# Performance work log

Hardware: AMD Instinct MI355X
Metric: run time of the kernel (lower is better)

The kernel has to match this reference:

```python
"""One inference step (2 layers) of a hybrid causal decoder trunk serving a prompt group and a sample group with the same weights.

Per layer (pre-RMSNorm, plain residual adds):
  h = rmsnorm(x); one combined projection h @ w_in whose columns are partitioned into
    [S5 input u (512) | SWA q (8x64) k (2x64) v (2x64) | dilated q,k,v for 3 head groups (4x64 each) | 3 branch gates (3 x D_MODEL)]
  branch A: S5 complex-diagonal SSM (32 groups x 16 channels, 64-dim state per group), ZOH, associative scan, Re(C s)+D u, GELU-GLU
  branch B: sliding-window GQA (window 128, 8 q heads / 2 kv heads) with learned per-head attention sinks, NoPE
  branch C: dilated sliding-window attention, head groups (window,dilation) = (128,1),(512,4),(2048,16), keys gathered by stride,
            group outputs combined per position/head with weights proportional to their softmax denominators
  merged = sum_b sigmoid(gate_b) * (branch_b @ w_branch_b);  x += merged @ w_out
  x += relu(rmsnorm(x) @ w_up)^2 @ w_down
  x += sigmoid(rmsnorm(x) @ w_ple_gate) * (p[i] @ w_ple_proj)
Final RMSNorm.

Inputs: x_prompt (BATCH,SEQ,D_MODEL), x_sample (DEC_BATCH,DEC_SEQ,D_MODEL),
  cache_swa_kv (DEPTH,DEC_BATCH,min(128,PAST_LEN),2,2,64), cache_dil_d1_kv (DEPTH,DEC_BATCH,min(128,PAST_LEN),2,4,64),
  cache_dil_d4_kv (DEPTH,DEC_BATCH,min(512,PAST_LEN),2,4,64), cache_dil_d16_kv (DEPTH,DEC_BATCH,min(2048,PAST_LEN),2,4,64),
  state_ssm (DEPTH,DEC_BATCH,32,64,2) [real, imag], p_prompt (DEPTH,BATCH,SEQ,256), p_sample (DEPTH,DEC_BATCH,DEC_SEQ,256), weights.
KV buffers hold the last rows in chronological order (axis 3: 0 = key, 1 = value).

Returns (y_prompt (BATCH,SEQ,D), y_sample (DEC_BATCH,DEC_SEQ,D),
  new_swa_kv_prompt (DEPTH,BATCH,min(128,SEQ),2,2,64), new_dil_d1_kv_prompt (DEPTH,BATCH,min(128,SEQ),2,4,64),
  new_dil_d4_kv_prompt (DEPTH,BATCH,min(512,SEQ),2,4,64), new_dil_d16_kv_prompt (DEPTH,BATCH,min(2048,SEQ),2,4,64),
  new_ssm_prompt (DEPTH,BATCH,32,64,2),
  new_swa_kv_sample (DEPTH,DEC_BATCH,DEC_SEQ,2,2,64), new_dil_d1_kv_sample, new_dil_d4_kv_sample, new_dil_d16_kv_sample
  (each (DEPTH,DEC_BATCH,DEC_SEQ,2,4,64): the rows for positions PAST_LEN..PAST_LEN+DEC_SEQ-1),
  new_ssm_sample (DEPTH,DEC_BATCH,32,64,2)).
"""
import math
import jax, jax.numpy as jnp
from jax import lax
import numpy as np

D_MODEL = 1024
BATCH = 8
SEQ = 4096
DEPTH = 2
DEC_BATCH = 128
DEC_SEQ = 1
PAST_LEN = 16384

HEAD_DIM = 64
SSM_GROUP = 16
SSM_WIDTH = 512
SSM_GROUPS = SSM_WIDTH // SSM_GROUP
SSM_STATE = 64
SWA_WINDOW = 128
SWA_Q_HEADS = 8
SWA_KV_HEADS = 2
DIL_PAIRS = ((128, 1), (512, 4), (2048, 16))
DIL_HEADS = 4
BAND = 128
N_BRANCH = 3
D_FF = 4 * D_MODEL
PLE_DIM = 256
EPS = 1e-6

SWA_Q_W = SWA_Q_HEADS * HEAD_DIM
SWA_KV_W = SWA_KV_HEADS * HEAD_DIM
DIL_W = DIL_HEADS * HEAD_DIM
SPLITS = (SSM_WIDTH, SWA_Q_W, SWA_KV_W, SWA_KV_W) + (DIL_W,) * (3 * len(DIL_PAIRS)) + (D_MODEL,) * N_BRANCH
D_IN = sum(SPLITS)


def rmsnorm(x, g):
    xf = x.astype(jnp.float32)
    y = xf * lax.rsqrt(jnp.mean(xf * xf, axis=-1, keepdims=True) + EPS)
    return (y * g.astype(jnp.float32)).astype(x.dtype)


def cplx_affine_combine(e1, e2):
    a1r, a1i, b1r, b1i = e1
    a2r, a2i, b2r, b2i = e2
    return (a2r * a1r - a2i * a1i,
            a2r * a1i + a2i * a1r,
            a2r * b1r - a2i * b1i + b2r,
            a2r * b1i + a2i * b1r + b2i)


def ssm_branch(u, h0, lw):
    '''S5 layer. u (N,T,SSM_WIDTH), h0 (N,G,P,2) carried state. Returns GLU output (N,T,SSM_WIDTH), final state (N,G,P,2).'''
    n, t, _ = u.shape
    f32 = jnp.float32
    a_re, a_im = lw['a_re'].astype(f32), lw['a_im'].astype(f32)
    dt = jnp.exp(lw['log_dt'].astype(f32))[:, None]
    mag = jnp.exp(a_re * dt)
    lam_r, lam_i = mag * jnp.cos(a_im * dt), mag * jnp.sin(a_im * dt)
    den = a_re * a_re + a_im * a_im
    zr = ((lam_r - 1.0) * a_re + lam_i * a_im) / den
    zi = (lam_i * a_re - (lam_r - 1.0) * a_im) / den
    b_re, b_im = lw['b_re'].astype(f32), lw['b_im'].astype(f32)
    bb_r = zr[..., None] * b_re - zi[..., None] * b_im
    bb_i = zr[..., None] * b_im + zi[..., None] * b_re
    ug = jnp.swapaxes(u.astype(f32).reshape(n, t, SSM_GROUPS, SSM_GROUP), 0, 1)
    x_r = jnp.einsum('tngh,gph->tngp', ug, bb_r)
    x_i = jnp.einsum('tngh,gph->tngp', ug, bb_i)
    h0r, h0i = h0[..., 0].astype(f32), h0[..., 1].astype(f32)
    x_r = x_r.at[0].add(lam_r * h0r - lam_i * h0i)
    x_i = x_i.at[0].add(lam_r * h0i + lam_i * h0r)
    shape = (t, 1, SSM_GROUPS, SSM_STATE)
    _, _, s_r, s_i = lax.associative_scan(
        cplx_affine_combine,
        (jnp.broadcast_to(lam_r, shape), jnp.broadcast_to(lam_i, shape), x_r, x_i), axis=0)
    y = (jnp.einsum('tngp,ghp->tngh', s_r, lw['c_re'].astype(f32))
         - jnp.einsum('tngp,ghp->tngh', s_i, lw['c_im'].astype(f32)))
    y = y + lw['d'].astype(f32).reshape(SSM_GROUPS, SSM_GROUP) * ug
    y = jnp.swapaxes(y, 0, 1).reshape(n, t, SSM_WIDTH)
    g = jax.nn.gelu(y)
    out = g * jax.nn.sigmoid(g @ lw['w_glu'].astype(f32) + lw['b_glu'].astype(f32))
    return out.astype(u.dtype), jnp.stack([s_r[-1], s_i[-1]], axis=-1)


def banded_attention(q, k, v, sink):
    '''Causal band: query i reads keys i-BAND..i. q (N,L,Hq,dh), k/v (N,L,Hkv,dh).
    Returns out (N,L,Hq,dh) and float32 log softmax denominator (N,L,Hq).'''
    n, l, hq, dh = q.shape
    hkv = k.shape[2]
    grp = hq // hkv
    nb = -(-l // BAND)
    padw = ((0, 0), (0, nb * BAND - l), (0, 0), (0, 0))
    q, k, v = jnp.pad(q, padw), jnp.pad(k, padw), jnp.pad(v, padw)
    qb = q.reshape(n, nb, BAND, hkv, grp, dh)

    def prev_and_cur(a):
        ab = a.reshape(n, nb, BAND, hkv, dh)
        prev = jnp.concatenate([jnp.zeros_like(ab[:, :1]), ab[:, :-1]], axis=1)
        return jnp.concatenate([prev, ab], axis=2)

    kb, vb = prev_and_cur(k), prev_and_cur(v)
    s = jnp.einsum('nbqhgd,nbkhd->nbhgqk', qb, kb, preferred_element_type=jnp.float32) * (dh ** -0.5)
    qi = jnp.arange(BAND)[:, None]
    kj = jnp.arange(2 * BAND)[None, :]
    dist = qi + BAND - kj
    kpos = (jnp.arange(nb)[:, None, None] - 1) * BAND + kj[None]
    mask = ((dist >= 0) & (dist <= BAND))[None] & (kpos >= 0)
    s = jnp.where(mask[None, :, None, None], s, -jnp.inf)
    lse = jax.nn.logsumexp(s, axis=-1)
    if sink is not None:
        lse = jnp.logaddexp(lse, sink.astype(jnp.float32).reshape(hkv, grp, 1))
    p = jnp.exp(s - lse[..., None]).astype(v.dtype)
    o = jnp.einsum('nbhgqk,nbkhd->nbqhgd', p, vb).reshape(n, nb * BAND, hq, dh)[:, :l]
    lse = lse.transpose(0, 1, 4, 2, 3).reshape(n, nb * BAND, hq)[:, :l]
    return o, lse


def gathered_attention(q, k_all, v_all, idx, valid, sink):
    '''q (N,T,Hq,dh); k_all/v_all (N,L,Hkv,dh); idx/valid (T,K) gathered key rows per query.'''
    n, t, hq, dh = q.shape
    hkv = k_all.shape[2]
    grp = hq // hkv
    kg, vg = k_all[:, idx], v_all[:, idx]
    qg = q.reshape(n, t, hkv, grp, dh)
    s = jnp.einsum('nthgd,ntkhd->nthgk', qg, kg, preferred_element_type=jnp.float32) * (dh ** -0.5)
    s = jnp.where(valid[None, :, None, None, :], s, -jnp.inf)
    lse = jax.nn.logsumexp(s, axis=-1)
    if sink is not None:
        lse = jnp.logaddexp(lse, sink.astype(jnp.float32).reshape(hkv, grp))
    p = jnp.exp(s - lse[..., None]).astype(v_all.dtype)
    o = jnp.einsum('nthgk,ntkhd->nthgd', p, vg).reshape(n, t, hq, dh)
    return o, lse.reshape(n, t, hq)


def window_index(window, dilation, buf_len, n_new):
    offs = jnp.arange(window // dilation + 1) * dilation
    idx = buf_len + jnp.arange(n_new)[:, None] - offs[None, :]
    return jnp.maximum(idx, 0), idx >= 0


def to_strided(a, d):
    n, l = a.shape[:2]
    rest = a.shape[2:]
    return jnp.swapaxes(a.reshape(n, l // d, d, *rest), 1, 2).reshape(n * d, l // d, *rest)


def from_strided(a, d, n):
    ld = a.shape[1]
    rest = a.shape[2:]
    return jnp.swapaxes(a.reshape(n, d, ld, *rest), 1, 2).reshape(n, ld * d, *rest)


def token_mixer(h, lw, cache):
    '''Parallel gated branches. cache is None for the prompt group, else dict of per-sequence buffers.'''
    n, t, _ = h.shape
    z = jnp.einsum('btd,de->bte', h, lw['w_in'])
    offs = [int(o) for o in np.cumsum(SPLITS)[:-1]]
    pieces = jnp.split(z, offs, axis=-1)
    u = pieces[0]
    g_a, g_b, g_c = pieces[-N_BRANCH:]
    heads = lambda a: a.reshape(n, t, -1, HEAD_DIM)
    q_s, k_s, v_s = heads(pieces[1]), heads(pieces[2]), heads(pieces[3])

    h0 = jnp.zeros((n, SSM_GROUPS, SSM_STATE, 2), jnp.float32) if cache is None else cache['ssm']
    o_a, ssm_new = ssm_branch(u, h0, lw)

    if cache is None:
        o_b, _ = banded_attention(q_s, k_s, v_s, lw['sinks'])
        keep = min(SWA_WINDOW, t)
        swa_new = jnp.stack([k_s[:, t - keep:], v_s[:, t - keep:]], axis=2)
    else:
        buf = cache['swa']
        idx, valid = window_index(SWA_WINDOW, 1, buf.shape[1], t)
        o_b, _ = gathered_attention(q_s, jnp.concatenate([buf[:, :, 0], k_s], axis=1),
                                    jnp.concatenate([buf[:, :, 1], v_s], axis=1), idx, valid, lw['sinks'])
        swa_new = jnp.stack([k_s, v_s], axis=2)

    outs, lses, dil_new = [], [], []
    for gi, (win, dil) in enumerate(DIL_PAIRS):
        q_d, k_d, v_d = (heads(a) for a in pieces[4 + 3 * gi: 7 + 3 * gi])
        if cache is None:
            o, lse = banded_attention(to_strided(q_d, dil), to_strided(k_d, dil), to_strided(v_d, dil), None)
            o, lse = from_strided(o, dil, n), from_strided(lse, dil, n)
            keep = min(win, t)
            dil_new.append(jnp.stack([k_d[:, t - keep:], v_d[:, t - keep:]], axis=2))
        else:
            buf = cache['dil'][gi]
            idx, valid = window_index(win, dil, buf.shape[1], t)
            o, lse = gathered_attention(q_d, jnp.concatenate([buf[:, :, 0], k_d], axis=1),
                                        jnp.concatenate([buf[:, :, 1], v_d], axis=1), idx, valid, None)
            dil_new.append(jnp.stack([k_d, v_d], axis=2))
        outs.append(o)
        lses.append(lse)
    w = jax.nn.softmax(jnp.stack(lses), axis=0)[..., None]
    o_c = jnp.sum(w * jnp.stack(outs).astype(jnp.float32), axis=0).astype(h.dtype)

    y_a = o_a @ lw['w_branch_a']
    y_b = o_b.reshape(n, t, SWA_Q_W) @ lw['w_branch_b']
    y_c = o_c.reshape(n, t, DIL_W) @ lw['w_branch_c']
    merged = jax.nn.sigmoid(g_a) * y_a + jax.nn.sigmoid(g_b) * y_b + jax.nn.sigmoid(g_c) * y_c
    return merged @ lw['w_out'], (swa_new, dil_new[0], dil_new[1], dil_new[2], ssm_new)


def decoder_layer(x, p_l, lw, cache):
    mix, st = token_mixer(rmsnorm(x, lw['g_mix']), lw, cache)
    x = x + mix
    hm = rmsnorm(x, lw['g_mlp'])
    x = x + jnp.square(jax.nn.relu(hm @ lw['w_up'])) @ lw['w_down']
    gate = jax.nn.sigmoid(rmsnorm(x, lw['g_ple']) @ lw['w_ple_gate'])
    x = x + gate * (p_l @ lw['w_ple_proj'])
    return x, st


def setup_inputs(seed: int = 0) -> dict:
    key = jax.random.key(seed)
    ks = jax.random.split(key, 40)
    f32 = jnp.float32
    nrm = lambda i, shape, scale: scale * jax.random.normal(ks[i], shape, f32)
    L = DEPTH
    G, P, H = SSM_GROUPS, SSM_STATE, SSM_GROUP
    kv_shape = lambda win, nh: (L, DEC_BATCH, min(win, PAST_LEN), 2, nh, HEAD_DIM)
    return {
        'x_prompt': nrm(0, (BATCH, SEQ, D_MODEL), 1.0),
        'x_sample': nrm(1, (DEC_BATCH, DEC_SEQ, D_MODEL), 1.0),
        'cache_swa_kv': nrm(2, kv_shape(SWA_WINDOW, SWA_KV_HEADS), 1.0),
        'cache_dil_d1_kv': nrm(3, kv_shape(DIL_PAIRS[0][0], DIL_HEADS), 1.0),
        'cache_dil_d4_kv': nrm(4, kv_shape(DIL_PAIRS[1][0], DIL_HEADS), 1.0),
        'cache_dil_d16_kv': nrm(5, kv_shape(DIL_PAIRS[2][0], DIL_HEADS), 1.0),
        'state_ssm': nrm(6, (L, DEC_BATCH, G, P, 2), 0.1),
        'p_prompt': nrm(7, (L, BATCH, SEQ, PLE_DIM), 1.0),
        'p_sample': nrm(8, (L, DEC_BATCH, DEC_SEQ, PLE_DIM), 1.0),
        'w_in': nrm(9, (L, D_MODEL, D_IN), D_MODEL ** -0.5),
        'g_mix': 1.0 + nrm(10, (L, D_MODEL), 0.01),
        'ssm_a_re': -0.5 + nrm(11, (L, G, P), 0.01),
        'ssm_a_im': jnp.pi * jnp.arange(P, dtype=f32) + nrm(12, (L, G, P), 0.01),
        'ssm_log_dt': jax.random.uniform(ks[13], (L, G), f32, math.log(1e-3), math.log(1e-1)),
        'ssm_b_re': nrm(14, (L, G, P, H), (2 * H) ** -0.5),
        'ssm_b_im': nrm(15, (L, G, P, H), (2 * H) ** -0.5),
        'ssm_c_re': nrm(16, (L, G, H, P), P ** -0.5),
        'ssm_c_im': nrm(17, (L, G, H, P), P ** -0.5),
        'ssm_d': nrm(18, (L, SSM_WIDTH), 1.0),
        'w_glu': nrm(19, (L, SSM_WIDTH, SSM_WIDTH), SSM_WIDTH ** -0.5),
        'b_glu': nrm(20, (L, SSM_WIDTH), 0.01),
        'attn_sinks': nrm(21, (L, SWA_Q_HEADS), 0.5),
        'w_branch_a': nrm(22, (L, SSM_WIDTH, D_MODEL), SSM_WIDTH ** -0.5),
        'w_branch_b': nrm(23, (L, SWA_Q_W, D_MODEL), SWA_Q_W ** -0.5),
        'w_branch_c': nrm(24, (L, DIL_W, D_MODEL), DIL_W ** -0.5),
        'w_out': nrm(25, (L, D_MODEL, D_MODEL), D_MODEL ** -0.5),
        'g_mlp': 1.0 + nrm(26, (L, D_MODEL), 0.01),
        'w_up': nrm(27, (L, D_MODEL, D_FF), D_MODEL ** -0.5),
        'w_down': nrm(28, (L, D_FF, D_MODEL), D_FF ** -0.5),
        'g_ple': 1.0 + nrm(29, (L, D_MODEL), 0.01),
        'w_ple_gate': nrm(30, (L, D_MODEL, D_MODEL), D_MODEL ** -0.5),
        'w_ple_proj': nrm(31, (L, PLE_DIM, D_MODEL), PLE_DIM ** -0.5),
        'g_final': 1.0 + nrm(32, (D_MODEL,), 0.01),
    }


def reference(x_prompt, x_sample, cache_swa_kv, cache_dil_d1_kv, cache_dil_d4_kv, cache_dil_d16_kv, state_ssm,
              p_prompt, p_sample, w_in, g_mix, ssm_a_re, ssm_a_im, ssm_log_dt, ssm_b_re, ssm_b_im, ssm_c_re,
              ssm_c_im, ssm_d, w_glu, b_glu, attn_sinks, w_branch_a, w_branch_b, w_branch_c, w_out, g_mlp,
              w_up, w_down, g_ple, w_ple_gate, w_ple_proj, g_final):
    yp, ys = x_prompt, x_sample
    st_p, st_s = [], []
    for l in range(DEPTH):
        lw = {'w_in': w_in[l], 'g_mix': g_mix[l], 'a_re': ssm_a_re[l], 'a_im': ssm_a_im[l],
              'log_dt': ssm_log_dt[l], 'b_re': ssm_b_re[l], 'b_im': ssm_b_im[l], 'c_re': ssm_c_re[l],
              'c_im': ssm_c_im[l], 'd': ssm_d[l], 'w_glu': w_glu[l], 'b_glu': b_glu[l], 'sinks': attn_sinks[l],
              'w_branch_a': w_branch_a[l], 'w_branch_b': w_branch_b[l], 'w_branch_c': w_branch_c[l],
              'w_out': w_out[l], 'g_mlp': g_mlp[l], 'w_up': w_up[l], 'w_down': w_down[l], 'g_ple': g_ple[l],
              'w_ple_gate': w_ple_gate[l], 'w_ple_proj': w_ple_proj[l]}
        cache_l = {'swa': cache_swa_kv[l],
                   'dil': (cache_dil_d1_kv[l], cache_dil_d4_kv[l], cache_dil_d16_kv[l]),
                   'ssm': state_ssm[l]}
        yp, sp = decoder_layer(yp, p_prompt[l], lw, None)
        ys, ss = decoder_layer(ys, p_sample[l], lw, cache_l)
        st_p.append(sp)
        st_s.append(ss)
    yp = rmsnorm(yp, g_final)
    ys = rmsnorm(ys, g_final)
    stk = lambda sts, i: jnp.stack([s[i] for s in sts])
    return (yp, ys,
            stk(st_p, 0), stk(st_p, 1), stk(st_p, 2), stk(st_p, 3), stk(st_p, 4),
            stk(st_s, 0), stk(st_s, 1), stk(st_s, 2), stk(st_s, 3), stk(st_s, 4))
```

## Files before the change

### kernel.hip

```cpp
#include <hip/hip_runtime.h>
#include <cstdio>
#include <cstdint>

#ifndef MK_ONE_LAUNCH
#define MK_ONE_LAUNCH 1
#endif
#ifndef REPS
#define REPS 0
#endif

#define LAS __attribute__((address_space(3)))
#define GAS __attribute__((address_space(1)))
typedef unsigned short bf16_t;
typedef short bf16x8 __attribute__((ext_vector_type(8)));
typedef short s16x4 __attribute__((ext_vector_type(4)));
typedef float f32x4 __attribute__((ext_vector_type(4)));
typedef float f32x2 __attribute__((ext_vector_type(2)));
typedef float f32x16 __attribute__((ext_vector_type(16)));
typedef unsigned u32x4 __attribute__((ext_vector_type(4)));
typedef unsigned u32x2 __attribute__((ext_vector_type(2)));
typedef __bf16 bf16x2_t __attribute__((ext_vector_type(2)));

constexpr int D = 1024, NBATCH = 8, SEQ = 4096, MP = NBATCH * SEQ  , MS = 128  , MT = MP + MS, MTP = 33024;
constexpr int DIN = 6656, DFF = 4096, PLE = 256, NLAYER = 2;
constexpr int ZC_U = 0, ZC_QS = 512, ZC_KS = 1024, ZC_VS = 1152, ZC_DIL = 1280, ZC_GATE = 3584;
constexpr int OBR_LD = 1280;
constexpr int XLD = 1280;
constexpr float EPS = 1e-6f;
constexpr float LOG2E = 1.4426950408889634f, LN2 = 0.6931471805599453f;
constexpr float SCL2 = 0.125f * LOG2E;

constexpr size_t O_YP = 0, O_YS = O_YP + (size_t)MP * D, O_SWAP = O_YS + (size_t)MS * D, O_D1P = O_SWAP + 2ull * 8 * 128 * 256, O_D4P = O_D1P + 2ull * 8 * 128 * 512,
                 O_D16P = O_D4P + 2ull * 8 * 512 * 512, O_SSMP = O_D16P + 2ull * 8 * 2048 * 512, O_SWAS = O_SSMP + 2ull * 8 * 32 * 64 * 2, O_D1S = O_SWAS + 2ull * 128 * 256,
                 O_D4S = O_D1S + 2ull * 128 * 512, O_D16S = O_D4S + 2ull * 128 * 512, O_SSMS = O_D16S + 2ull * 128 * 512, O_END = O_SSMS + 2ull * 128 * 32 * 64 * 2;

constexpr size_t al(size_t x) { return (x + 4095) & ~(size_t)4095; }
constexpr size_t WS_CTL = 0, CTL_BYTES = 65536;
constexpr size_t WO_IN = 0, WO_GLU = WO_IN + (size_t)DIN * D, WO_BR = WO_GLU + 512 * 512  , WO_OUT = WO_BR + 1024 * 1280,
                 WO_UP = WO_OUT + 1024 * 1024, WO_DOWN = WO_UP + (size_t)DFF * D, WO_PGP = WO_DOWN + (size_t)D * DFF  , WL_ELEMS = WO_PGP + 1024 * 1280;
constexpr size_t WS_W = al(WS_CTL + CTL_BYTES), WL_BYTES = al(WL_ELEMS * 2);
constexpr size_t SO_KT = 0  , SO_GT = SO_KT + 32 * 4096 * 2  , SO_F = SO_GT + 32 * 16 * 16 * 128 * 2  ,
                 SO_LAM16 = SO_F + 32 * 128 * 256 * 2  , SO_LAM = SO_LAM16 + 32 * 64 * 2 * 4  , SO_BB = SO_LAM + 32 * 64 * 2 * 4  ,
                 SL_BYTES = al(SO_BB + 32 * 64 * 16 * 2 * 4);
constexpr size_t WS_SSM = WS_W + NLAYER * WL_BYTES;
constexpr size_t WS_XB0 = WS_SSM + NLAYER * SL_BYTES, XB_BYTES = al((size_t)MTP * XLD * 2);
constexpr size_t WS_XB1 = WS_XB0 + XB_BYTES;
constexpr size_t WS_SSQ0 = WS_XB1 + XB_BYTES, SSQ_BYTES = al((size_t)MTP * 16 * 4);
constexpr size_t WS_SSQ1 = WS_SSQ0 + SSQ_BYTES;
constexpr size_t WS_Z = WS_SSQ1 + SSQ_BYTES;
constexpr size_t WS_OBR = WS_Z + al((size_t)MTP * DIN * 2);
constexpr size_t WS_ODIL = WS_OBR + al((size_t)MTP * OBR_LD * 2);
constexpr size_t WS_LSE = WS_ODIL + al(3ull * MTP * 256 * 2);
constexpr size_t WS_E = WS_LSE + al(3ull * MTP * 4 * 4);
constexpr size_t WS_SIN = WS_E + al(2048ull * 32 * 128 * 4);
constexpr size_t WS_GACT = WS_SIN + al(2048ull * 32 * 128 * 2);
constexpr size_t WS_MERGED = WS_GACT + al((size_t)MTP * 512 * 2);
constexpr size_t WS_HID = WS_MERGED + al((size_t)MTP * D * 2);
constexpr size_t WS_PP = WS_HID + al((size_t)MTP * DFF * 2);
constexpr size_t WS_END = WS_PP + al((size_t)MTP * D * 2);
constexpr size_t WS_XDUM = WS_END, WS_XBDUM = WS_XDUM + al((size_t)MTP * D * 4), WS_SSQDUM = WS_XBDUM + XB_BYTES, WS_END_PROBE = WS_SSQDUM + SSQ_BYTES;

__device__ __forceinline__ float bf2f(bf16_t b) { return __uint_as_float((unsigned)b << 16); }
__device__ __forceinline__ float bflo(unsigned w) { return __uint_as_float(w << 16); }
__device__ __forceinline__ float bfhi(unsigned w) { return __uint_as_float(w & 0xffff0000u); }
__device__ __forceinline__ unsigned pk2(float lo, float hi) { f32x2 v = {lo, hi}; bf16x2_t b = __builtin_convertvector(v, bf16x2_t); return __builtin_bit_cast(unsigned, b); }
__device__ __forceinline__ bf16_t f2bf(float f) { return (bf16_t)(pk2(f, 0.f) & 0xffffu); }
__device__ __forceinline__ u32x4 pack8(f32x4 a, f32x4 b) { u32x4 w; w.x = pk2(a[0], a[1]); w.y = pk2(a[2], a[3]); w.z = pk2(b[0], b[1]); w.w = pk2(b[2], b[3]); return w; }
__device__ __forceinline__ void unpack8(u32x4 w, f32x4& a, f32x4& b) { a = (f32x4){bflo(w.x), bfhi(w.x), bflo(w.y), bfhi(w.y)}; b = (f32x4){bflo(w.z), bfhi(w.z), bflo(w.w), bfhi(w.w)}; }
__device__ __forceinline__ float sigmoidf_(float x) { return __builtin_amdgcn_rcpf(1.f + __builtin_amdgcn_exp2f(-LOG2E * x)); }
__device__ __forceinline__ float gelu_tanh(float x) { const float u = 0.7978845608028654f * (x + 0.044715f * x * x * x); return x * __builtin_amdgcn_rcpf(1.f + __builtin_amdgcn_exp2f(-2.f * LOG2E * u)); }
__device__ __forceinline__ float wave_sum(float v) {
#pragma unroll
    for (int o = 1; o < 64; o <<= 1) v += __shfl_xor(v, o);
    return v;
}
#define LDS_WAIT() asm volatile("s_waitcnt lgkmcnt(0)" ::: "memory")
#define VM_WAIT() asm volatile("s_waitcnt vmcnt(0)" ::: "memory")

namespace pg8 {
constexpr int BM = 256, BK = 64, HALF = 128, HTB = HALF * BK * 2, STAGE_BYTES = 8 * HTB, NXCD = 8, WGM = 4;
__host__ __device__ __forceinline__ int lds_byte(int r, int c) { const int st = (r >> 4) * 2 + (c >> 5), rr = r & 15, cc = c & 31, ob = rr * 64 + cc * 2; return st * 1024 + (ob ^ (((ob >> 9) & 1) << 5)); }
__host__ __device__ __forceinline__ void stage_rc(int b, int& R, int& C) { const int st = b / 1024, sb = b % 1024, swz = sb ^ (((sb >> 9) & 1) << 5); R = (st >> 1) * 16 + swz / 64; C = (st & 1) * 32 + (swz % 64) / 2; }
__host__ __device__ __forceinline__ int perm32(int rho) { const int n = rho >> 4, i = rho & 15; return 8 * (i >> 2) + 4 * n + (i & 3); }
struct Unit { int pm, pn; };
struct Gemm { const bf16_t* A; const bf16_t* Bt; int M, N, K, lda, ldb; };
struct StaticOrder {
    int nM, nN, nwg, G, c;
    __host__ __device__ void init(int M, int N, int G_, int c_) { nM = M / BM; nN = N / BM; nwg = nM * nN; G = G_; c = c_; }
    __host__ __device__ bool next(int i, Unit& u) const {
        const long L = (long)i * G + c; if (L >= nwg) return false;
        int wgid = (int)L; { const int q = nwg / NXCD, r = nwg % NXCD, xcd = wgid % NXCD, off = wgid / NXCD; wgid = (xcd < r ? xcd * (q + 1) : r * (q + 1) + (xcd - r) * q) + off; }
        const int nig = WGM * nN, gid = wgid / nig, fm = gid * WGM, gsz = (nM - fm) < WGM ? (nM - fm) : WGM;
        u.pm = fm + ((wgid % nig) % gsz); u.pn = (wgid % nig) / gsz; return true;
    }
    __device__ __forceinline__ void a_ready(const Unit&) const {}
    __device__ __forceinline__ void done(const Unit&) const {}
};

template <class Epi, class Sched, bool ALIGN_EPI = false, bool SP2 = false>
__device__ __forceinline__ void gemm_phase(LAS unsigned char* lds, const Gemm g, const Sched& S, const Epi& E) {
    int tid_ = threadIdx.x; asm volatile("" : "+v"(tid_));
    const int tid = tid_, wid = __builtin_amdgcn_readfirstlane(tid >> 6), lane = tid & 63, wr = wid >> 2, wc = wid & 3, fr = lane & 15, fq = lane >> 4;
    const int K = g.K, nt = K / BK, lda = g.lda, ldb = g.ldb;
    unsigned voffA[2], voffB[2];
#pragma unroll
    for (int i = 0; i < 2; ++i) { int R, C; stage_rc(tid * 16 + i * 8192, R, C); const int Rb = Epi::PERM ? ((R & ~31) + perm32(R & 31)) : R;
        voffA[i] = (unsigned)(R * lda + C) * 2u; voffB[i] = (unsigned)(Rb * ldb + C) * 2u; }
    const size_t kstep = (size_t)(BK * 2);
    const size_t hstepA = (size_t)HALF * lda * 2, hstepB = (size_t)HALF * ldb * 2;
    const size_t tstepA = 2 * hstepA, tstepB = 2 * hstepB;
    const unsigned ldsw = (unsigned)wid * 1024u;
    const int aoff = lds_byte(wr * 64 + fr, fq * 8), boff = lds_byte(wc * 32 + fr, fq * 8);
#define PG8_SA(b, h) (((b) * 2 + (h)) * HTB)
#define PG8_SB(b, h) ((4 + (b) * 2 + (h)) * HTB)
#define PG8_STAGE(bufoff, gbase, voff) do { _Pragma("unroll") for (int _i = 0; _i < 2; ++_i) \
        __builtin_amdgcn_global_load_lds((const unsigned*)((const char*)(gbase) + (voff)[_i]), (LAS unsigned*)(lds + (bufoff) + ldsw + _i * 8192), 16, 0, 0); } while (0)
#define PG8_LDA(dst, b, h) do { _Pragma("unroll") for (int m = 0; m < 4; ++m) _Pragma("unroll") for (int k = 0; k < 2; ++k) dst[m][k] = *(const LAS bf16x8*)(lds + PG8_SA(b, h) + aoff + m * 2048 + k * 1024); } while (0)
#define PG8_LDB(dst, b, h) do { _Pragma("unroll") for (int n = 0; n < 2; ++n) _Pragma("unroll") for (int k = 0; k < 2; ++k) dst[n][k] = *(const LAS bf16x8*)(lds + PG8_SB(b, h) + boff + n * 2048 + k * 1024); } while (0)
#define PG8_MMA(ai, bj, At, Bt) do { __builtin_amdgcn_s_setprio(1); _Pragma("unroll") for (int m = 0; m < 4; ++m) _Pragma("unroll") for (int n = 0; n < 2; ++n) _Pragma("unroll") for (int k = 0; k < 2; ++k) \
        acc[ai][bj][m][n] = __builtin_amdgcn_mfma_f32_16x16x32_bf16(Bt[n][k], At[m][k], acc[ai][bj][m][n], 0, 0, 0); __builtin_amdgcn_s_setprio(0); } while (0)
#define PG8_WAIT_V(n) asm volatile("s_waitcnt vmcnt(" #n ")" ::: "memory")
#define PG8_WAIT_L(n) asm volatile("s_waitcnt lgkmcnt(" #n ")" ::: "memory")
#define PG8_BAR __builtin_amdgcn_s_barrier()
#define PG8_SCHED __builtin_amdgcn_sched_barrier(0)
    Unit cur, nxt; int ui = 0;
    if (!S.next(0, cur)) return;
    f32x4 acc[2][2][4][2];
#pragma unroll
    for (int a = 0; a < 2; ++a)
#pragma unroll
        for (int b = 0; b < 2; ++b)
#pragma unroll
            for (int m = 0; m < 4; ++m)
#pragma unroll
                for (int n = 0; n < 2; ++n) acc[a][b][m][n] = (f32x4){0.f, 0.f, 0.f, 0.f};
    bf16x8 At[4][2], B0[2][2], B1[2][2];
    const char* cA = (const char*)g.A + (size_t)cur.pm * tstepA; const char* cB = (const char*)g.Bt + (size_t)cur.pn * tstepB;
    S.a_ready(cur);
    if constexpr (SP2) {
        PG8_STAGE(PG8_SB(0, 0), cB, voffB); PG8_STAGE(PG8_SB(0, 1), cB + hstepB, voffB); PG8_STAGE(PG8_SA(0, 0), cA, voffA); PG8_STAGE(PG8_SA(0, 1), cA + hstepA, voffA);
        if (wr == 1) PG8_BAR;
        PG8_WAIT_V(2); PG8_BAR;
        PG8_STAGE(PG8_SB(1, 0), cB + kstep, voffB); PG8_STAGE(PG8_SA(1, 0), cA + kstep, voffA); PG8_STAGE(PG8_SB(1, 1), cB + hstepB + kstep, voffB);
        PG8_WAIT_V(6); PG8_BAR;
    } else {
        PG8_STAGE(PG8_SB(0, 0), cB, voffB); PG8_STAGE(PG8_SA(0, 0), cA, voffA); PG8_STAGE(PG8_SB(0, 1), cB + hstepB, voffB); PG8_STAGE(PG8_SA(0, 1), cA + hstepA, voffA);
        if (wr == 1) PG8_BAR;
        PG8_WAIT_V(4); PG8_BAR;
        PG8_STAGE(PG8_SB(1, 0), cB + kstep, voffB); PG8_STAGE(PG8_SA(1, 0), cA + kstep, voffA); PG8_STAGE(PG8_SB(1, 1), cB + hstepB + kstep, voffB);
        PG8_WAIT_V(6); PG8_BAR;
    }
    for (;;) {
        const bool has_next = S.next(ui + 1, nxt);
        const char* nA = has_next ? (const char*)g.A + (size_t)nxt.pm * tstepA : cA; const char* nB = has_next ? (const char*)g.Bt + (size_t)nxt.pn * tstepB : cB;
        for (int t = 0; t < nt; t += 2) {
            if constexpr (Epi::FLUSH) { if (E.is_flush(t)) { if constexpr (ALIGN_EPI) { if (wr == 0) PG8_BAR; }
                Unit uu = cur; { int oz = 0; asm volatile("" : "+s"(oz)); uu.pm += oz; }
                E.flush(acc, uu, t, wr, wc, fr, fq);
                if constexpr (!Epi::KEEP) {
#pragma unroll
                for (int a = 0; a < 2; ++a)
#pragma unroll
                    for (int b = 0; b < 2; ++b)
#pragma unroll
                        for (int m = 0; m < 4; ++m)
#pragma unroll
                            for (int n = 0; n < 2; ++n) acc[a][b][m][n] = (f32x4){0.f, 0.f, 0.f, 0.f}; }
                if constexpr (ALIGN_EPI) { if (wr == 1) PG8_BAR; } } }
            const bool last = (t == nt - 2);
            const char* a1 = cA + (size_t)(t + 1) * kstep;
            const char* a2 = last ? nA : cA + (size_t)(t + 2) * kstep; const char* b2 = last ? nB : cB + (size_t)(t + 2) * kstep;
            const char* a3 = a2 + kstep; const char* b3 = b2 + kstep;
            if (last && has_next) S.a_ready(nxt);
            if constexpr (SP2) {
            PG8_LDB(B0, 0, 0); PG8_LDB(B1, 0, 1); PG8_SCHED; PG8_LDA(At, 0, 0); PG8_STAGE(PG8_SA(1, 1), a1 + hstepA, voffA);
            PG8_WAIT_V(8); PG8_WAIT_L(0); PG8_BAR; PG8_MMA(0, 0, At, B0); PG8_MMA(0, 1, At, B1); PG8_BAR; PG8_SCHED;
            PG8_LDA(At, 0, 1); PG8_STAGE(PG8_SB(0, 0), b2, voffB); PG8_STAGE(PG8_SB(0, 1), b2 + hstepB, voffB); PG8_STAGE(PG8_SA(0, 0), a2, voffA);
            PG8_WAIT_V(8); PG8_WAIT_L(0); PG8_BAR; PG8_MMA(1, 0, At, B0); PG8_MMA(1, 1, At, B1); PG8_BAR; PG8_SCHED;
            PG8_LDB(B0, 1, 0); PG8_LDB(B1, 1, 1); PG8_SCHED; PG8_LDA(At, 1, 0); PG8_STAGE(PG8_SA(0, 1), a2 + hstepA, voffA);
            PG8_WAIT_V(8); PG8_WAIT_L(0); PG8_BAR; PG8_MMA(0, 0, At, B0); PG8_MMA(0, 1, At, B1); PG8_BAR; PG8_SCHED;
            PG8_LDA(At, 1, 1); PG8_STAGE(PG8_SB(1, 0), b3, voffB); PG8_STAGE(PG8_SB(1, 1), b3 + hstepB, voffB); PG8_STAGE(PG8_SA(1, 0), a3, voffA);
            PG8_WAIT_V(8); PG8_WAIT_L(0); PG8_BAR; PG8_MMA(1, 0, At, B0); PG8_MMA(1, 1, At, B1); PG8_BAR; PG8_SCHED;
            } else {
            PG8_LDB(B0, 0, 0); PG8_SCHED; PG8_LDA(At, 0, 0); PG8_STAGE(PG8_SA(1, 1), a1 + hstepA, voffA);
            PG8_WAIT_L(8); PG8_BAR; PG8_WAIT_L(0); PG8_MMA(0, 0, At, B0); PG8_BAR; PG8_SCHED;
            PG8_LDB(B1, 0, 1); PG8_STAGE(PG8_SB(0, 0), b2, voffB);
            PG8_BAR; PG8_WAIT_L(0); PG8_MMA(0, 1, At, B1); PG8_BAR;
            PG8_LDA(At, 0, 1); PG8_STAGE(PG8_SA(0, 0), a2, voffA);
            PG8_BAR; PG8_WAIT_L(0); PG8_MMA(1, 0, At, B0); PG8_BAR; PG8_SCHED;
            PG8_STAGE(PG8_SB(0, 1), b2 + hstepB, voffB);
            PG8_WAIT_V(6); PG8_BAR; PG8_MMA(1, 1, At, B1); PG8_BAR;
            PG8_LDB(B0, 1, 0); PG8_SCHED; PG8_LDA(At, 1, 0); PG8_STAGE(PG8_SA(0, 1), a2 + hstepA, voffA);
            PG8_WAIT_L(8); PG8_BAR; PG8_WAIT_L(0); PG8_MMA(0, 0, At, B0); PG8_BAR; PG8_SCHED;
            PG8_LDB(B1, 1, 1); PG8_STAGE(PG8_SB(1, 0), b3, voffB);
            PG8_BAR; PG8_WAIT_L(0); PG8_MMA(0, 1, At, B1); PG8_BAR;
            PG8_LDA(At, 1, 1); PG8_STAGE(PG8_SA(1, 0), a3, voffA);
            PG8_BAR; PG8_WAIT_L(0); PG8_MMA(1, 0, At, B0); PG8_BAR; PG8_SCHED;
            PG8_STAGE(PG8_SB(1, 1), b3 + hstepB, voffB);
            PG8_WAIT_V(6); PG8_BAR; PG8_MMA(1, 1, At, B1); PG8_BAR;
            }
        }
        if constexpr (ALIGN_EPI) { if (wr == 0) PG8_BAR; }
        E(acc, cur, wr, wc, fr, fq); S.done(cur);
        if (!has_next) break;
#pragma unroll
        for (int a = 0; a < 2; ++a)
#pragma unroll
            for (int b = 0; b < 2; ++b)
#pragma unroll
                for (int m = 0; m < 4; ++m)
#pragma unroll
                    for (int n = 0; n < 2; ++n) acc[a][b][m][n] = (f32x4){0.f, 0.f, 0.f, 0.f};
        cur = nxt; cA = nA; cB = nB; ++ui;
        if constexpr (ALIGN_EPI) { if (wr == 1) PG8_BAR; }
    }
    PG8_WAIT_V(0);
    if constexpr (!ALIGN_EPI) { if (wr == 0) PG8_BAR; }
    PG8_BAR;
#undef PG8_SA
#undef PG8_SB
#undef PG8_STAGE
#undef PG8_LDA
#undef PG8_LDB
#undef PG8_MMA
#undef PG8_WAIT_V
#undef PG8_WAIT_L
#undef PG8_BAR
#undef PG8_SCHED
}
}

__device__ __forceinline__ float row_rstd(const float* ssq, int row, int fq) {
    const f32x4 p = *(const f32x4*)(ssq + (size_t)row * 16 + 4 * fq);
    float s = (p[0] + p[1]) + (p[2] + p[3]);
    s += __shfl_xor(s, 16); s += __shfl_xor(s, 32);
    return rsqrtf(s * (1.f / D) + EPS);
}
struct FWin { static constexpr bool FLUSH = false, KEEP = false; const float* ssq; bf16_t* z;
    __device__ __forceinline__ float ctx(int row, int fq) const { return row_rstd(ssq, row, fq); }
    __device__ __forceinline__ void operator()(int row, int col, float rs, f32x4 v0, f32x4 v1) const { __builtin_nontemporal_store(pack8(v0 * rs, v1 * rs), (u32x4*)(z + (size_t)row * DIN + col)); } };
struct FGlu { static constexpr bool FLUSH = false, KEEP = false; const bf16_t* gact; const float* bias; bf16_t* obr;
    __device__ __forceinline__ float ctx(int, int) const { return 0.f; }
    __device__ __forceinline__ void operator()(int row, int col, float, f32x4 v0, f32x4 v1) const {
        f32x4 g0, g1; unpack8(*(const u32x4*)(gact + (size_t)row * 512 + col), g0, g1);
        const f32x4 b0 = *(const f32x4*)(bias + col), b1 = *(const f32x4*)(bias + col + 4);
#pragma unroll
        for (int i = 0; i < 4; ++i) { g0[i] *= sigmoidf_(v0[i] + b0[i]); g1[i] *= sigmoidf_(v1[i] + b1[i]); }
        *(u32x4*)(obr + (size_t)row * OBR_LD + col) = pack8(g0, g1); } };
template <bool FIRST> struct FBranch { static constexpr bool FLUSH = false, KEEP = false; const bf16_t* zgate; bf16_t* merged;
    __device__ __forceinline__ float ctx(int, int) const { return 0.f; }
    __device__ __forceinline__ void operator()(int row, int col, float, f32x4 v0, f32x4 v1) const {
        f32x4 g0, g1; unpack8(*(const u32x4*)(zgate + (size_t)row * DIN + col), g0, g1);
        f32x4 m0 = {0.f, 0.f, 0.f, 0.f}, m1 = {0.f, 0.f, 0.f, 0.f};
        if (!FIRST) unpack8(*(const u32x4*)(merged + (size_t)row * D + col), m0, m1);
#pragma unroll
        for (int i = 0; i < 4; ++i) { m0[i] += sigmoidf_(g0[i]) * v0[i]; m1[i] += sigmoidf_(g1[i]) * v1[i]; }
        *(u32x4*)(merged + (size_t)row * D + col) = pack8(m0, m1); } };
struct FUp { static constexpr bool FLUSH = false, KEEP = false; const float* ssq; bf16_t* hid;
    __device__ __forceinline__ float ctx(int row, int fq) const { return row_rstd(ssq, row, fq); }
    __device__ __forceinline__ void operator()(int row, int col, float rs, f32x4 v0, f32x4 v1) const {
#pragma unroll
        for (int i = 0; i < 4; ++i) { float a = fmaxf(v0[i] * rs, 0.f), b = fmaxf(v1[i] * rs, 0.f); v0[i] = a * a; v1[i] = b * b; }
        __builtin_nontemporal_store(pack8(v0, v1), (u32x4*)(hid + (size_t)row * DFF + col)); } };
struct FPp { static constexpr bool FLUSH = false, KEEP = false; bf16_t* pp;
    __device__ __forceinline__ float ctx(int, int) const { return 0.f; }
    __device__ __forceinline__ void operator()(int row, int col, float, f32x4 v0, f32x4 v1) const { *(u32x4*)(pp + (size_t)row * D + col) = pack8(v0, v1); } };
__device__ __forceinline__ float sig_ratio(float gn, float gd) {
    gn = __builtin_amdgcn_fmed3f(gn, -30.f, 30.f); gd = __builtin_amdgcn_fmed3f(gd, -30.f, 30.f);
    return (1.f + __builtin_amdgcn_exp2f(-LOG2E * gd)) * __builtin_amdgcn_rcpf(1.f + __builtin_amdgcn_exp2f(-LOG2E * gn)); }
struct FBr { static constexpr bool FLUSH = true, KEEP = true; const bf16_t* z; bf16_t* merged;
    __device__ __forceinline__ float ctx(int, int) const { return 0.f; }
    __device__ __forceinline__ bool is_flush(int t) const { return t == 8 || t == 16; }
    __device__ __forceinline__ void flush(int t, int row, int col, float, f32x4& v0, f32x4& v1) const {
        const int gc = (t == 8) ? ZC_GATE : ZC_GATE + 1024;
        f32x4 n0, n1, d0, d1; unpack8(__builtin_nontemporal_load((const u32x4*)(z + (size_t)row * DIN + gc + col)), n0, n1); unpack8(*(const u32x4*)(z + (size_t)row * DIN + gc + 1024 + col), d0, d1);
#pragma unroll
        for (int i = 0; i < 4; ++i) { v0[i] *= sig_ratio(n0[i], d0[i]); v1[i] *= sig_ratio(n1[i], d1[i]); } }
    __device__ __forceinline__ void operator()(int row, int col, float, f32x4 v0, f32x4 v1) const {
        f32x4 g0, g1; unpack8(__builtin_nontemporal_load((const u32x4*)(z + (size_t)row * DIN + ZC_GATE + 2048 + col)), g0, g1);
#pragma unroll
        for (int i = 0; i < 4; ++i) { v0[i] *= sigmoidf_(g0[i]); v1[i] *= sigmoidf_(g1[i]); }
        *(u32x4*)(merged + (size_t)row * D + col) = pack8(v0, v1); } };
__device__ __forceinline__ float sumsq8(f32x4 a, f32x4 b) { return ((a[0] * a[0] + a[1] * a[1]) + (a[2] * a[2] + a[3] * a[3])) + ((b[0] * b[0] + b[1] * b[1]) + (b[2] * b[2] + b[3] * b[3])); }
struct FRes { static constexpr bool FLUSH = false, KEEP = false; const bf16_t* xin; bf16_t* xout;
    __device__ __forceinline__ float ctx(int, int) const { return 0.f; }
    __device__ __forceinline__ float operator()(int row, int col, float, f32x4 v0, f32x4 v1) const {
        f32x4 x0, x1; unpack8(*(const u32x4*)(xin + (size_t)row * XLD + col), x0, x1); x0 += v0; x1 += v1;
        *(u32x4*)(xout + (size_t)row * XLD + col) = pack8(x0, x1); return sumsq8(x0, x1); } };
struct FPg { static constexpr bool FLUSH = false, KEEP = false; const float* ssq; const bf16_t* pp; const bf16_t* xin; bf16_t* xout;
    __device__ __forceinline__ float ctx(int row, int fq) const { return row_rstd(ssq, row, fq); }
    __device__ __forceinline__ float operator()(int row, int col, float rs, f32x4 v0, f32x4 v1) const {
        f32x4 p0, p1, x0, x1; unpack8(*(const u32x4*)(pp + (size_t)row * D + col), p0, p1); unpack8(*(const u32x4*)(xin + (size_t)row * XLD + col), x0, x1);
#pragma unroll
        for (int i = 0; i < 4; ++i) { x0[i] += sigmoidf_(v0[i] * rs) * p0[i]; x1[i] += sigmoidf_(v1[i] * rs) * p1[i]; }
        *(u32x4*)(xout + (size_t)row * XLD + col) = pack8(x0, x1); return sumsq8(x0, x1); } };
struct FPgBig { static constexpr bool FLUSH = true, KEEP = false; const float* ssq; bf16_t* gb; const bf16_t* xin; bf16_t* xout;
    __device__ __forceinline__ float ctx(int row, int fq) const { return row_rstd(ssq, row, fq); }
    __device__ __forceinline__ bool is_flush(int t) const { return t == 16; }
    __device__ __forceinline__ void flush(int, int row, int col, float rs, f32x4& a0, f32x4& a1) const { f32x4 v0 = a0, v1 = a1;
#pragma unroll
        for (int i = 0; i < 4; ++i) { v0[i] = sigmoidf_(v0[i] * rs); v1[i] = sigmoidf_(v1[i] * rs); }
        *(u32x4*)(gb + (size_t)row * D + col) = pack8(v0, v1); }
    __device__ __forceinline__ float operator()(int row, int col, float, f32x4 v0, f32x4 v1) const {
        f32x4 g0, g1, x0, x1; unpack8(*(const u32x4*)(gb + (size_t)row * D + col), g0, g1); unpack8(*(const u32x4*)(xin + (size_t)row * XLD + col), x0, x1);
        x0 += g0 * v0; x1 += g1 * v1;
        *(u32x4*)(xout + (size_t)row * XLD + col) = pack8(x0, x1); return sumsq8(x0, x1); } };

template <class F> struct EpiP { static constexpr bool PERM = true, FLUSH = F::FLUSH, KEEP = F::KEEP; F f;
    template <bool FL, class ACC> __device__ __forceinline__ void run(ACC& acc, const pg8::Unit& u, int t, int wr, int wc, int fr, int fq) const {
#pragma unroll
        for (int ai = 0; ai < 2; ++ai)
#pragma unroll
            for (int m = 0; m < 4; ++m) { const int row = u.pm * 256 + ai * 128 + wr * 64 + m * 16 + fr; const float c = f.ctx(row, fq);
#pragma unroll
                for (int bj = 0; bj < 2; ++bj) { const int col = u.pn * 256 + bj * 128 + wc * 32 + 8 * fq;
                    if constexpr (FL) f.flush(t, row, col, c, acc[ai][bj][m][0], acc[ai][bj][m][1]); else f(row, col, c, acc[ai][bj][m][0], acc[ai][bj][m][1]); }
                if (m == 3) asm volatile("" ::: "memory"); } }
    __device__ __forceinline__ void operator()(const f32x4 (&acc)[2][2][4][2], const pg8::Unit& u, int wr, int wc, int fr, int fq) const { run<false>(acc, u, 0, wr, wc, fr, fq); }
    __device__ __forceinline__ bool is_flush(int t) const { return f.is_flush(t); }
    __device__ __forceinline__ void flush(f32x4 (&acc)[2][2][4][2], const pg8::Unit& u, int t, int wr, int wc, int fr, int fq) const { run<true>(acc, u, t, wr, wc, fr, fq); } };
template <class F> struct EpiR { static constexpr bool PERM = true, FLUSH = F::FLUSH, KEEP = F::KEEP; F f; float* ssq_out;
    template <bool FL, class ACC> __device__ __forceinline__ void run(ACC& acc, const pg8::Unit& u, int t, int wr, int wc, int fr, int fq) const {
#pragma unroll
        for (int ai = 0; ai < 2; ++ai)
#pragma unroll
            for (int m = 0; m < 4; ++m) { const int row = u.pm * 256 + ai * 128 + wr * 64 + m * 16 + fr; const float c = f.ctx(row, fq); float sq = 0.f;
#pragma unroll
                for (int bj = 0; bj < 2; ++bj) { const int col = u.pn * 256 + bj * 128 + wc * 32 + 8 * fq;
                    if constexpr (FL) f.flush(t, row, col, c, acc[ai][bj][m][0], acc[ai][bj][m][1]); else sq += f(row, col, c, acc[ai][bj][m][0], acc[ai][bj][m][1]); }
                if constexpr (!FL) { sq += __shfl_xor(sq, 16); sq += __shfl_xor(sq, 32);
                    if (fq == 0) ssq_out[(size_t)row * 16 + u.pn * 4 + wc] = sq; }
                if (m == 3) asm volatile("" ::: "memory"); } }
    __device__ __forceinline__ void operator()(const f32x4 (&acc)[2][2][4][2], const pg8::Unit& u, int wr, int wc, int fr, int fq) const { run<false>(acc, u, 0, wr, wc, fr, fq); }
    __device__ __forceinline__ bool is_flush(int t) const { return f.is_flush(t); }
    __device__ __forceinline__ void flush(f32x4 (&acc)[2][2][4][2], const pg8::Unit& u, int t, int wr, int wc, int fr, int fq) const { run<true>(acc, u, t, wr, wc, fr, fq); } };

template <bool RES, class F>
__device__ __forceinline__ void skinny_gemm(LAS unsigned char* lds, const bf16_t* A, int lda, const bf16_t* Bt, int ldb, int N, int K, const F& f, float* ssq_out, bool idem = false) {
    int tid_ = threadIdx.x; asm volatile("" : "+v"(tid_));
    const int tid = tid_, wid = __builtin_amdgcn_readfirstlane(tid >> 6), lane = tid & 63, fr = lane & 15, fq = lane >> 4;
    const int nunits = 8 * (N / 64), G = gridDim.x, kw = K / 8;
    LAS f32x4* part = (LAS f32x4*)lds;
    for (int rs = 0; rs < ((REPS && idem) ? 2 : 1); ++rs)
    for (int u = blockIdx.x; u < nunits; u += G) {
        const int rt = u & 7, cg = u >> 3, row0 = MP + 16 * rt, col0 = 64 * cg;
        const bf16_t* ap = A + (size_t)(row0 + fr) * lda + wid * kw + 8 * fq;
        const bf16_t* bp[4];
#pragma unroll
        for (int n = 0; n < 4; ++n) bp[n] = Bt + (size_t)(col0 + 32 * (n >> 1) + 8 * (fr >> 2) + 4 * (n & 1) + (fr & 3)) * ldb + wid * kw + 8 * fq;
        f32x4 acc[4];
#pragma unroll
        for (int n = 0; n < 4; ++n) acc[n] = (f32x4){0.f, 0.f, 0.f, 0.f};
#pragma unroll 4
        for (int k = 0; k < kw; k += 32) { const bf16x8 a = *(const bf16x8*)(ap + k);
#pragma unroll
            for (int n = 0; n < 4; ++n) acc[n] = __builtin_amdgcn_mfma_f32_16x16x32_bf16(*(const bf16x8*)(bp[n] + k), a, acc[n], 0, 0, 0); }
#pragma unroll
        for (int n = 0; n < 4; ++n) part[(wid * 4 + n) * 64 + lane] = acc[n];
        __syncthreads();
        if (wid == 0) {
#pragma unroll
            for (int n = 0; n < 4; ++n) { f32x4 s = part[n * 64 + lane];
#pragma unroll
                for (int w = 1; w < 8; ++w) s += part[(w * 4 + n) * 64 + lane];
                acc[n] = s; }
            const int row = row0 + fr; const float c = f.ctx(row, fq);
            if constexpr (RES) { float sq = 0.f;
#pragma unroll
                for (int gq = 0; gq < 2; ++gq) sq += f(row, col0 + 32 * gq + 8 * fq, c, acc[2 * gq], acc[2 * gq + 1]);
                sq += __shfl_xor(sq, 16); sq += __shfl_xor(sq, 32);
                if (fq == 0) ssq_out[(size_t)row * 16 + cg] = sq;
            } else {
#pragma unroll
                for (int gq = 0; gq < 2; ++gq) f(row, col0 + 32 * gq + 8 * fq, c, acc[2 * gq], acc[2 * gq + 1]);
            }
        }
        __syncthreads();
    }
}

__device__ __forceinline__ void attn_unit(const bf16_t* z, long rowbase, int dstride, int qt, int qcol, int kcol, int vcol, bf16_t* obase, int ldo, float* lsep,
                                          bool has_sink, float sink2, LAS unsigned char* wl, int lane) {
    const int r32 = lane & 31, hi = lane >> 5;
    const float NEG = -__builtin_inff();
    bf16x8 qf[4], kf[5][4];
    { const bf16_t* zq = z + (size_t)(rowbase + (long)(32 * qt + r32) * dstride) * DIN + qcol + 8 * hi;
#pragma unroll
      for (int s = 0; s < 4; ++s) qf[s] = *(const bf16x8*)(zq + 16 * s); }
#pragma unroll
    for (int j = 0; j < 5; ++j) { const int kt = (qt - 4 + j) < 0 ? 0 : (qt - 4 + j);
        const bf16_t* zk = z + (size_t)(rowbase + (long)(32 * kt + r32) * dstride) * DIN + kcol + 8 * hi;
#pragma unroll
        for (int s = 0; s < 4; ++s) kf[j][s] = *(const bf16x8*)(zk + 16 * s); }
    f32x16 S[5];
#pragma unroll
    for (int j = 0; j < 5; ++j) { f32x16 acc;
#pragma unroll
        for (int r = 0; r < 16; ++r) acc[r] = 0.f;
#pragma unroll
        for (int s = 0; s < 4; ++s) acc = __builtin_amdgcn_mfma_f32_32x32x16_bf16(kf[j][s], qf[s], acc, 0, 0, 0);
        S[j] = acc; }
    u32x4 vr[3][4];
    const bf16_t* zv = z + (size_t)(rowbase + (long)(lane >> 3) * dstride) * DIN + vcol + 8 * (lane & 7);
#define LOADV(j) do { const int kt_ = (qt - 4 + (j)) < 0 ? 0 : (qt - 4 + (j)); _Pragma("unroll") for (int i = 0; i < 4; ++i) vr[(j) % 3][i] = *(const u32x4*)(zv + (size_t)((long)(32 * kt_ + 8 * i) * dstride) * DIN); } while (0)
    LOADV(0); LOADV(1); LOADV(2);
    float m = NEG;
#pragma unroll
    for (int j = 0; j < 5; ++j) { const bool tv = (qt - 4 + j) >= 0;
#pragma unroll
        for (int r = 0; r < 16; ++r) { const int kk = (r & 3) + 8 * (r >> 2) + 4 * hi; float v = S[j][r];
            if (j == 0) v = (kk < r32) ? NEG : v;
            if (j == 4) v = (kk > r32) ? NEG : v;
            if (j < 4) v = tv ? v : NEG;
            S[j][r] = v; m = fmaxf(m, v); } }
    m = fmaxf(m, __shfl_xor(m, 32));
    float m2 = m * SCL2;
    if (has_sink) m2 = fmaxf(m2, sink2);
    float l = 0.f;
#pragma unroll
    for (int j = 0; j < 5; ++j)
#pragma unroll
        for (int r = 0; r < 16; ++r) { const float p = __builtin_amdgcn_exp2f(__builtin_fmaf(S[j][r], SCL2, -m2)); S[j][r] = p; l += p; }
    l += __shfl_xor(l, 32);
    if (has_sink) l += __builtin_amdgcn_exp2f(sink2 - m2);
    const float inv = 1.f / l;
    f32x16 O0, O1;
#pragma unroll
    for (int r = 0; r < 16; ++r) { O0[r] = 0.f; O1[r] = 0.f; }
    const int q4 = (lane & 15) >> 2, p4 = lane & 3, blk = (lane >> 4) & 1;
    const LAS unsigned char* trb = wl + (4 * hi + q4) * 144 + (16 * blk + 4 * p4) * 2;
#pragma unroll
    for (int j = 0; j < 5; ++j) {
#pragma unroll
        for (int i = 0; i < 4; ++i) { const int c = lane + 64 * i, key = c >> 3, cc = c & 7; *(LAS u32x4*)(wl + key * 144 + cc * 16) = vr[j % 3][i]; }
        if (j < 2) LOADV(j + 3);
#pragma unroll
        for (int s2 = 0; s2 < 2; ++s2) {
            u32x4 pw; pw.x = pk2(S[j][8 * s2 + 0] * inv, S[j][8 * s2 + 1] * inv); pw.y = pk2(S[j][8 * s2 + 2] * inv, S[j][8 * s2 + 3] * inv);
            pw.z = pk2(S[j][8 * s2 + 4] * inv, S[j][8 * s2 + 5] * inv); pw.w = pk2(S[j][8 * s2 + 6] * inv, S[j][8 * s2 + 7] * inv);
            const bf16x8 pa = __builtin_bit_cast(bf16x8, pw);
#pragma unroll
            for (int dh = 0; dh < 2; ++dh) {
                const s16x4 lo = __builtin_bit_cast(s16x4, __builtin_amdgcn_ds_read_tr16_b64_v4i16((LAS s16x4*)(trb + (16 * s2) * 144 + 64 * dh)));
                const s16x4 hh = __builtin_bit_cast(s16x4, __builtin_amdgcn_ds_read_tr16_b64_v4i16((LAS s16x4*)(trb + (16 * s2 + 8) * 144 + 64 * dh)));
                const bf16x8 vb = __builtin_shufflevector(lo, hh, 0, 1, 2, 3, 4, 5, 6, 7);
                if (dh == 0) O0 = __builtin_amdgcn_mfma_f32_32x32x16_bf16(pa, vb, O0, 0, 0, 0);
                else         O1 = __builtin_amdgcn_mfma_f32_32x32x16_bf16(pa, vb, O1, 0, 0, 0);
            }
        }
    }
#pragma unroll
    for (int r = 0; r < 16; ++r) { const int q = (r & 3) + 8 * (r >> 2) + 4 * hi;
        *(LAS bf16_t*)(wl + q * 144 + r32 * 2) = f2bf(O0[r]); *(LAS bf16_t*)(wl + q * 144 + 64 + r32 * 2) = f2bf(O1[r]); }
#pragma unroll
    for (int i = 0; i < 4; ++i) { const int c = lane + 64 * i, q = c >> 3, cc = c & 7;
        const u32x4 v = *(const LAS u32x4*)(wl + q * 144 + cc * 16);
        *(u32x4*)(obase + (size_t)(rowbase + (long)(32 * qt + q) * dstride) * ldo + 8 * cc) = v; }
    if (lsep && hi == 0) lsep[(size_t)(rowbase + (long)(32 * qt + r32) * dstride) * 4] = (m2 + __builtin_amdgcn_logf(l)) * LN2;
#undef LOADV
}

__device__ __forceinline__ void skinny_branches(LAS unsigned char* lds, const bf16_t* A  , const bf16_t* Bt  , const bf16_t* z, bf16_t* merged, int wave_) {
    int tid_ = threadIdx.x; asm volatile("" : "+v"(tid_)); (void)wave_;
    const int wid = __builtin_amdgcn_readfirstlane(tid_ >> 6), lane = tid_ & 63, fr = lane & 15, fq = lane >> 4;
    const int br = wid < 3 ? 0 : (wid < 6 ? 1 : 2), wi = wid - (br == 0 ? 0 : br == 1 ? 3 : 6);
    const int s0 = br == 2 ? 32 + 4 * wi : 16 * br + (wi == 0 ? 0 : wi == 1 ? 6 : 11), s1 = br == 2 ? s0 + 4 : 16 * br + (wi == 0 ? 6 : wi == 1 ? 11 : 16);
    LAS f32x4* part = (LAS f32x4*)lds;
    const int G = gridDim.x;
    for (int u = blockIdx.x; u < 8 * (D / 64); u += G) {
        const int rt = u & 7, cg = u >> 3, row0 = MP + 16 * rt, col0 = 64 * cg;
        const bf16_t* ap = A + (size_t)(row0 + fr) * OBR_LD + 8 * fq;
        const bf16_t* bp[4];
#pragma unroll
        for (int n = 0; n < 4; ++n) bp[n] = Bt + (size_t)(col0 + 32 * (n >> 1) + 8 * (fr >> 2) + 4 * (n & 1) + (fr & 3)) * 1280 + 8 * fq;
        f32x4 acc[4];
#pragma unroll
        for (int n = 0; n < 4; ++n) acc[n] = (f32x4){0.f, 0.f, 0.f, 0.f};
#pragma unroll 6
        for (int st = s0; st < s1; ++st) { const bf16x8 a = *(const bf16x8*)(ap + 32 * st);
#pragma unroll
            for (int n = 0; n < 4; ++n) acc[n] = __builtin_amdgcn_mfma_f32_16x16x32_bf16(*(const bf16x8*)(bp[n] + 32 * st), a, acc[n], 0, 0, 0); }
#pragma unroll
        for (int n = 0; n < 4; ++n) part[(wid * 4 + n) * 64 + lane] = acc[n];
        __syncthreads();
        if (wid == 0) { const int row = row0 + fr;
#pragma unroll
            for (int gq = 0; gq < 2; ++gq) { const int col = col0 + 32 * gq + 8 * fq; f32x4 m0 = {0.f, 0.f, 0.f, 0.f}, m1 = m0;
#pragma unroll
                for (int b3 = 0; b3 < 3; ++b3) { const int w0 = b3 == 0 ? 0 : b3 == 1 ? 3 : 6, nw = b3 == 2 ? 2 : 3;
                    f32x4 s0v = part[(w0 * 4 + 2 * gq) * 64 + lane], s1v = part[(w0 * 4 + 2 * gq + 1) * 64 + lane];
#pragma unroll
                    for (int w = 1; w < 3; ++w) if (w < nw) { s0v += part[((w0 + w) * 4 + 2 * gq) * 64 + lane]; s1v += part[((w0 + w) * 4 + 2 * gq + 1) * 64 + lane]; }
                    f32x4 g0, g1; unpack8(*(const u32x4*)(z + (size_t)row * DIN + ZC_GATE + 1024 * b3 + col), g0, g1);
#pragma unroll
                    for (int i = 0; i < 4; ++i) { m0[i] += sigmoidf_(g0[i]) * s0v[i]; m1[i] += sigmoidf_(g1[i]) * s1v[i]; } }
                *(u32x4*)(merged + (size_t)row * D + col) = pack8(m0, m1); }
        }
        __syncthreads();
    }
}

__device__ __forceinline__ void skinny_ple(LAS unsigned char* lds, const bf16_t* A  , const bf16_t* Bt  , const float* ssq, bf16_t* xout, float* ssq_out) {
    int tid_ = threadIdx.x; asm volatile("" : "+v"(tid_));
    const int wid = __builtin_amdgcn_readfirstlane(tid_ >> 6), lane = tid_ & 63, fr = lane & 15, fq = lane >> 4;
    const int s0 = wid < 4 ? 5 * wid : (wid < 7 ? 20 + 4 * (wid - 4) : 32), s1 = wid < 4 ? s0 + 5 : (wid < 7 ? s0 + 4 : 40);
    LAS f32x4* part = (LAS f32x4*)lds;
    const int G = gridDim.x;
    for (int u = blockIdx.x; u < 8 * (D / 64); u += G) {
        const int rt = u & 7, cg = u >> 3, row0 = MP + 16 * rt, col0 = 64 * cg;
        const bf16_t* ap = A + (size_t)(row0 + fr) * XLD + 8 * fq;
        const bf16_t* bp[4];
#pragma unroll
        for (int n = 0; n < 4; ++n) bp[n] = Bt + (size_t)(col0 + 32 * (n >> 1) + 8 * (fr >> 2) + 4 * (n & 1) + (fr & 3)) * 1280 + 8 * fq;
        f32x4 acc[4];
#pragma unroll
        for (int n = 0; n < 4; ++n) acc[n] = (f32x4){0.f, 0.f, 0.f, 0.f};
#pragma unroll 8
        for (int st = s0; st < s1; ++st) { const bf16x8 a = *(const bf16x8*)(ap + 32 * st);
#pragma unroll
            for (int n = 0; n < 4; ++n) acc[n] = __builtin_amdgcn_mfma_f32_16x16x32_bf16(*(const bf16x8*)(bp[n] + 32 * st), a, acc[n], 0, 0, 0); }
#pragma unroll
        for (int n = 0; n < 4; ++n) part[(wid * 4 + n) * 64 + lane] = acc[n];
        __syncthreads();
        if (wid == 0) { const int row = row0 + fr; const float rs = row_rstd(ssq, row, fq); float sq = 0.f;
#pragma unroll
            for (int gq = 0; gq < 2; ++gq) { const int col = col0 + 32 * gq + 8 * fq;
                f32x4 g0 = part[(2 * gq) * 64 + lane], g1 = part[(2 * gq + 1) * 64 + lane];
#pragma unroll
                for (int w = 1; w < 7; ++w) { g0 += part[(w * 4 + 2 * gq) * 64 + lane]; g1 += part[(w * 4 + 2 * gq + 1) * 64 + lane]; }
                const f32x4 p0 = part[(7 * 4 + 2 * gq) * 64 + lane], p1 = part[(7 * 4 + 2 * gq + 1) * 64 + lane];
                f32x4 x0, x1; unpack8(*(const u32x4*)(A + (size_t)row * XLD + col), x0, x1);
#pragma unroll
                for (int i = 0; i < 4; ++i) { x0[i] += sigmoidf_(g0[i] * rs) * p0[i]; x1[i] += sigmoidf_(g1[i] * rs) * p1[i]; }
                *(u32x4*)(xout + (size_t)row * XLD + col) = pack8(x0, x1); sq += sumsq8(x0, x1); }
            sq += __shfl_xor(sq, 16); sq += __shfl_xor(sq, 32);
            if (fq == 0) ssq_out[(size_t)row * 16 + cg] = sq;
        }
        __syncthreads();
    }
}

struct AttnD { long rowbase; int dstride, qt0, qcol, kcol, vcol, ldo; bf16_t* obase; float* lsep; bool has_sink; float sink2; };
constexpr int ATT_V_OFF = 12 * 4608;
__device__ __forceinline__ AttnD attn_decode(int u, int hh, bf16_t* obr, bf16_t* odil, float* lse, const float* sinks) {
    AttnD d;
    if (u < 256) { const int blk = u & 15, kvh = (u >> 4) & 1, b = u >> 5, h = 4 * kvh + hh;
        d.rowbase = (long)b * SEQ; d.dstride = 1; d.qt0 = 8 * blk; d.qcol = ZC_QS + 64 * h; d.kcol = ZC_KS + 64 * kvh; d.vcol = ZC_VS + 64 * kvh;
        d.obase = obr + 512 + 64 * h; d.ldo = OBR_LD; d.lsep = nullptr; d.has_sink = true; d.sink2 = sinks[h] * LOG2E;
    } else { const int v = u - 256, gi = v >> 9, w = v & 511, blk16 = w & 15, h = (w >> 4) & 3, b = w >> 6, sh = 2 * gi, bps = 16 >> sh, r = blk16 / bps, blk = blk16 % bps, cb = ZC_DIL + 768 * gi;
        d.rowbase = (long)b * SEQ + r; d.dstride = 1 << sh; d.qt0 = 8 * blk; d.qcol = cb + 64 * h; d.kcol = cb + 256 + 64 * h; d.vcol = cb + 512 + 64 * h;
        d.obase = odil + (size_t)gi * MTP * 256 + 64 * h; d.ldo = 256; d.lsep = lse + (size_t)gi * MTP * 4 + h; d.has_sink = false; d.sink2 = 0.f; }
    return d;
}
__device__ __forceinline__ void attn_issue(const AttnD& d, const bf16_t* z, u32x4 (&pf)[12], bf16x8 (&qf)[4], int tid, int wave, int lane, int mode) {
    const int within = tid & 255, row = within >> 3, cc = within & 7, t0 = tid >> 8;
    if (mode == 2)
#pragma unroll
    for (int i = 0; i < 12; ++i) { const int tile = 2 * (i % 6) + t0; int kt = d.qt0 - 4 + tile; kt = kt < 0 ? 0 : kt;
        pf[i] = *(const u32x4*)(z + (size_t)(d.rowbase + (long)(32 * kt + row) * d.dstride) * DIN + (i < 6 ? d.kcol : d.vcol) + 8 * cc); }
    const int r32 = lane & 31, hi = lane >> 5;
    const bf16_t* zq = z + (size_t)(d.rowbase + (long)(32 * (d.qt0 + wave) + r32) * d.dstride) * DIN + d.qcol + 8 * hi;
#pragma unroll
    for (int s = 0; s < 4; ++s) qf[s] = *(const bf16x8*)(zq + 16 * s);
}
__device__ __forceinline__ void attn_stage(LAS unsigned char* lds, const u32x4 (&pf)[12], int tid) {
    const int within = tid & 255, row = within >> 3, cc = within & 7, t0 = tid >> 8;
#pragma unroll
    for (int i = 0; i < 12; ++i) { const int tile = 2 * (i % 6) + t0; *(LAS u32x4*)(lds + (i < 6 ? 0 : ATT_V_OFF) + tile * 4608 + row * 144 + cc * 16) = pf[i]; }
}
__device__ __forceinline__ void attn_wg_compute(const AttnD& d, const bf16x8 (&qf)[4], LAS unsigned char* lds, int wave, int lane, int mode, const AttnD& dn, const bf16_t* z, u32x4 (&pf)[12], bf16x8 (&qn)[4], int tid) {
    const int r32 = lane & 31, hi = lane >> 5, qt = d.qt0 + wave;
    const float NEG = -__builtin_inff();
    if (mode) attn_issue(dn, z, pf, qn, tid, wave, lane, mode);
    __builtin_amdgcn_sched_barrier(0);
    f32x16 S[5];
    const LAS unsigned char* kb = lds + wave * 4608 + r32 * 144 + 16 * hi;
#pragma unroll
    for (int j = 0; j < 5; ++j) { f32x16 acc;
#pragma unroll
        for (int r = 0; r < 16; ++r) acc[r] = 0.f;
#pragma unroll
        for (int s = 0; s < 4; ++s) acc = __builtin_amdgcn_mfma_f32_32x32x16_bf16(*(const LAS bf16x8*)(kb + j * 4608 + 32 * s), qf[s], acc, 0, 0, 0);
        S[j] = acc; }
    float m = NEG;
#pragma unroll
    for (int j = 0; j < 5; ++j) { const bool tv = (qt - 4 + j) >= 0;
#pragma unroll
        for (int r = 0; r < 16; ++r) { const int kk = (r & 3) + 8 * (r >> 2) + 4 * hi; float v = S[j][r];
            if (j == 0) v = (kk < r32) ? NEG : v;
            if (j == 4) v = (kk > r32) ? NEG : v;
            if (j < 4) v = tv ? v : NEG;
            S[j][r] = v; m = fmaxf(m, v); } }
    m = fmaxf(m, __shfl_xor(m, 32));
    float m2 = m * SCL2;
    if (d.has_sink) m2 = fmaxf(m2, d.sink2);
    u32x4 PW[5][2]; float l = 0.f;
#pragma unroll
    for (int j = 0; j < 5; ++j)
#pragma unroll
        for (int s2 = 0; s2 < 2; ++s2) { float p[8];
#pragma unroll
            for (int i = 0; i < 8; ++i) { p[i] = __builtin_amdgcn_exp2f(__builtin_fmaf(S[j][8 * s2 + i], SCL2, -m2)); l += p[i]; }
            PW[j][s2].x = pk2(p[0], p[1]); PW[j][s2].y = pk2(p[2], p[3]); PW[j][s2].z = pk2(p[4], p[5]); PW[j][s2].w = pk2(p[6], p[7]); }
    l += __shfl_xor(l, 32);
    if (d.has_sink) l += __builtin_amdgcn_exp2f(d.sink2 - m2);
    const float inv = __builtin_amdgcn_rcpf(l);
    LAS float* iscr = (LAS float*)(lds + 2 * ATT_V_OFF) + wave * 32;
    if (hi == 0) iscr[r32] = inv;
    f32x16 O0, O1;
#pragma unroll
    for (int r = 0; r < 16; ++r) { O0[r] = 0.f; O1[r] = 0.f; }
    const int q4 = (lane & 15) >> 2, p4 = lane & 3, blk = (lane >> 4) & 1;
    const LAS unsigned char* trb = lds + ATT_V_OFF + wave * 4608 + (4 * hi + q4) * 144 + (16 * blk + 4 * p4) * 2;
#pragma unroll
    for (int j = 0; j < 5; ++j) {
#pragma unroll
        for (int s2 = 0; s2 < 2; ++s2) {
            const bf16x8 pa = __builtin_bit_cast(bf16x8, PW[j][s2]);
#pragma unroll
            for (int dh = 0; dh < 2; ++dh) {
                const s16x4 lo = __builtin_bit_cast(s16x4, __builtin_amdgcn_ds_read_tr16_b64_v4i16((LAS s16x4*)(trb + j * 4608 + (16 * s2) * 144 + 64 * dh)));
                const s16x4 hh = __builtin_bit_cast(s16x4, __builtin_amdgcn_ds_read_tr16_b64_v4i16((LAS s16x4*)(trb + j * 4608 + (16 * s2 + 8) * 144 + 64 * dh)));
                const bf16x8 vb = __builtin_shufflevector(lo, hh, 0, 1, 2, 3, 4, 5, 6, 7);
                if (dh == 0) O0 = __builtin_amdgcn_mfma_f32_32x32x16_bf16(pa, vb, O0, 0, 0, 0);
                else         O1 = __builtin_amdgcn_mfma_f32_32x32x16_bf16(pa, vb, O1, 0, 0, 0);
            }
        }
    }
    bf16_t* ob = d.obase + (size_t)(d.rowbase + (long)(32 * qt + 4 * hi) * d.dstride) * d.ldo + r32;
#pragma unroll
    for (int g4 = 0; g4 < 4; ++g4) { const f32x4 iv = *(const LAS f32x4*)(iscr + 8 * g4 + 4 * hi);
#pragma unroll
        for (int i = 0; i < 4; ++i) { const int r = 4 * g4 + i, q = 8 * g4 + i; bf16_t* p = ob + (size_t)((long)q * d.dstride) * d.ldo; p[0] = f2bf(O0[r] * iv[i]); p[32] = f2bf(O1[r] * iv[i]); } }
    if (d.lsep && hi == 0) d.lsep[(size_t)(d.rowbase + (long)(32 * qt + r32) * d.dstride) * 4] = (m2 + __builtin_amdgcn_logf(l)) * LN2;
}

__device__ __forceinline__ void attn_phase_wg(const bf16_t* z, bf16_t* obr, bf16_t* odil, float* lse, const float* sinks, LAS unsigned char* lds, int bx, int G) {
    int tid_ = threadIdx.x; asm volatile("" : "+v"(tid_));
    const int tid = tid_, lane = tid & 63, wave = __builtin_amdgcn_readfirstlane(tid >> 6);
    u32x4 pf[12]; bf16x8 qf[4], qn[4];
    constexpr int NU = 256 + 1536;
    int u = (G % 8 == 0) ? (bx % 8) * 32 + (bx / 8) % 32 + (bx / 256) * 256 : bx;
    if (u < NU) { const AttnD d0 = attn_decode(u, 0, obr, odil, lse, sinks); attn_issue(d0, z, pf, qn, tid, wave, lane, 2); }
    for (; u < NU; u += G) {
        asm volatile("s_waitcnt lgkmcnt(0)\n\ts_barrier" ::: "memory");
        attn_stage(lds, pf, tid);
        asm volatile("s_waitcnt lgkmcnt(0)\n\ts_barrier" ::: "memory");
        const int nh = (u < 256) ? 4 : 1; const bool has_next = u + G < NU;
        for (int hh = 0; hh < nh; ++hh) {
            const AttnD d = attn_decode(u, hh, obr, odil, lse, sinks);
#pragma unroll
            for (int s = 0; s < 4; ++s) qf[s] = qn[s];
            const bool lasth = hh + 1 == nh; const int mode = lasth ? (has_next ? 2 : 0) : 1;
            const AttnD dn = lasth ? attn_decode(has_next ? u + G : u, 0, obr, odil, lse, sinks) : attn_decode(u, hh + 1, obr, odil, lse, sinks);
            attn_wg_compute(d, qf, lds, wave, lane, mode, dn, z, pf, qn, tid);
        }
    }
    __syncthreads();
}

__device__ __forceinline__ void sample_attn_core(const bf16_t* zrow  , int qcol, int kcol, int vcol, const float* cache  , int rowf  ,
                                                 int vofs  , int dil, bool has_sink, float sink2, LAS unsigned char* wl, int lane, f32x4& o_out, float& lse_out) {
    const int sub = lane & 15, kg = lane >> 4;
    const float NEG = -__builtin_inff();
    f32x4 q; { const u32x2 w = *(const u32x2*)(zrow + qcol + 4 * sub); q = (f32x4){bflo(w.x), bfhi(w.x), bflo(w.y), bfhi(w.y)}; }
    f32x4 kn; { const u32x2 w = *(const u32x2*)(zrow + kcol + 4 * sub); kn = (f32x4){bflo(w.x), bfhi(w.x), bflo(w.y), bfhi(w.y)}; }
    f32x4 vn; { const u32x2 w = *(const u32x2*)(zrow + vcol + 4 * sub); vn = (f32x4){bflo(w.x), bfhi(w.x), bflo(w.y), bfhi(w.y)}; }
    LAS float* scl = (LAS float*)wl;
    float m = NEG;
#pragma unroll 16
    for (int st = 0; st < 32; ++st) { const int key = 4 * st + kg;
        const f32x4 k4 = *(const f32x4*)(cache + (size_t)key * dil * rowf + 4 * sub);
        float d = (q[0] * k4[0] + q[1] * k4[1]) + (q[2] * k4[2] + q[3] * k4[3]);
        d += __shfl_xor(d, 1); d += __shfl_xor(d, 2); d += __shfl_xor(d, 4); d += __shfl_xor(d, 8);
        d *= SCL2; m = fmaxf(m, d);
        if (sub == 0) scl[st * 4 + kg] = d; }
    float sn = (q[0] * kn[0] + q[1] * kn[1]) + (q[2] * kn[2] + q[3] * kn[3]);
    sn += __shfl_xor(sn, 1); sn += __shfl_xor(sn, 2); sn += __shfl_xor(sn, 4); sn += __shfl_xor(sn, 8);
    sn *= SCL2;
    m = fmaxf(m, sn);
    m = fmaxf(m, __shfl_xor(m, 16)); m = fmaxf(m, __shfl_xor(m, 32));
    if (has_sink) m = fmaxf(m, sink2);
    float l = 0.f; f32x4 o = {0.f, 0.f, 0.f, 0.f};
#pragma unroll 16
    for (int st = 0; st < 32; ++st) { const int key = 4 * st + kg; const float p = __builtin_amdgcn_exp2f(scl[st * 4 + kg] - m); l += p;
        const f32x4 v4 = *(const f32x4*)(cache + (size_t)key * dil * rowf + vofs + 4 * sub); o += v4 * p; }
    l += __shfl_xor(l, 16); l += __shfl_xor(l, 32);
#pragma unroll
    for (int i = 0; i < 4; ++i) { o[i] += __shfl_xor(o[i], 16); o[i] += __shfl_xor(o[i], 32); }
    const float pn = __builtin_amdgcn_exp2f(sn - m); l += pn; o += vn * pn;
    if (has_sink) l += __builtin_amdgcn_exp2f(sink2 - m);
    const float inv = 1.f / l;
    o_out = o * inv; lse_out = (m + __builtin_amdgcn_logf(l)) * LN2;
}

__device__ __forceinline__ void sample_dil_unit(const bf16_t* zrow, int cb, const float* cache  , int dil, bf16_t* orow  , float* lserow  , LAS unsigned char* wl, int lane) {
    const int sub = lane & 15, head = lane >> 4, co = 64 * head + 4 * sub;
    f32x4 q; { const u32x2 w = *(const u32x2*)(zrow + cb + co); q = (f32x4){bflo(w.x), bfhi(w.x), bflo(w.y), bfhi(w.y)}; }
    f32x4 kn; { const u32x2 w = *(const u32x2*)(zrow + cb + 256 + co); kn = (f32x4){bflo(w.x), bfhi(w.x), bflo(w.y), bfhi(w.y)}; }
    f32x4 vn; { const u32x2 w = *(const u32x2*)(zrow + cb + 512 + co); vn = (f32x4){bflo(w.x), bfhi(w.x), bflo(w.y), bfhi(w.y)}; }
    LAS float* scl = (LAS float*)wl;
    const float* kp = cache + co; const size_t rs = (size_t)dil * 512;
    float m = -__builtin_inff();
#pragma unroll 1
    for (int s0 = 0; s0 < 128; s0 += 32) { f32x4 kb[32];
#pragma unroll
        for (int i = 0; i < 32; ++i) kb[i] = __builtin_nontemporal_load((const f32x4*)(kp + (size_t)(s0 + i) * rs));
#pragma unroll
        for (int i = 0; i < 32; ++i) { float d = (q[0] * kb[i][0] + q[1] * kb[i][1]) + (q[2] * kb[i][2] + q[3] * kb[i][3]);
            d += __shfl_xor(d, 1); d += __shfl_xor(d, 2); d += __shfl_xor(d, 4); d += __shfl_xor(d, 8);
            d *= SCL2; m = fmaxf(m, d); if (sub == 0) scl[(s0 + i) * 4 + head] = d; } }
    float sn = (q[0] * kn[0] + q[1] * kn[1]) + (q[2] * kn[2] + q[3] * kn[3]);
    sn += __shfl_xor(sn, 1); sn += __shfl_xor(sn, 2); sn += __shfl_xor(sn, 4); sn += __shfl_xor(sn, 8);
    sn *= SCL2; m = fmaxf(m, sn);
    float l = 0.f; f32x4 o = {0.f, 0.f, 0.f, 0.f};
#pragma unroll 1
    for (int s0 = 0; s0 < 128; s0 += 32) { f32x4 vb[32];
#pragma unroll
        for (int i = 0; i < 32; ++i) vb[i] = __builtin_nontemporal_load((const f32x4*)(kp + 256 + (size_t)(s0 + i) * rs));
#pragma unroll
        for (int i = 0; i < 32; ++i) { const float p = __builtin_amdgcn_exp2f(scl[(s0 + i) * 4 + head] - m); l += p; o += vb[i] * p; } }
    const float pn = __builtin_amdgcn_exp2f(sn - m); l += pn; o += vn * pn;
    const float inv = __builtin_amdgcn_rcpf(l);
    { u32x2 w; w.x = pk2(o[0] * inv, o[1] * inv); w.y = pk2(o[2] * inv, o[3] * inv); *(u32x2*)(orow + co) = w; }
    if (sub == 0) lserow[head] = (m + __builtin_amdgcn_logf(l)) * LN2;
}

#define XB_TMO      128
#define XB_XCNT(j)  (256  + 64 * (j))
#define XB_XSUB(j)  (1280 + 64 * (j))
#define XB_XGEN(j)  (2304 + 64 * (j))
#define XB_TOP      3328
#define XB_TOPGEN   3392
#define XCD_BAR_WORDS 3456
#define XB_SPIN_CAP (1u << 18)
__device__ __forceinline__ unsigned xb_ld(unsigned* p)              { return __hip_atomic_load(p, __ATOMIC_RELAXED, __HIP_MEMORY_SCOPE_AGENT); }
__device__ __forceinline__ unsigned xb_add(unsigned* p, unsigned v) { return __hip_atomic_fetch_add(p, v, __ATOMIC_RELAXED, __HIP_MEMORY_SCOPE_AGENT); }
__device__ __forceinline__ unsigned xb_xcc_id() { return (unsigned)__builtin_amdgcn_s_getreg((3 << 11) | 20) & 0xFu; }
#define XB_SPIN(cond, bar) do { unsigned _sp = 0; while (cond) { __builtin_amdgcn_s_sleep(1); \
    if ((++_sp & 255u) == 0u) { if (xb_ld(&(bar)[XB_TMO])) break; if (_sp > XB_SPIN_CAP) { atomicAdd(&(bar)[XB_TMO], 1u); break; } } } } while (0)
struct XcdBarrier { unsigned* bar; unsigned x; volatile LAS unsigned* st; };
__device__ __forceinline__ XcdBarrier xcd_barrier_post(unsigned* bar, volatile LAS unsigned* st) {
    XcdBarrier b; b.bar = bar; b.x = xb_xcc_id(); b.st = st;
    if (threadIdx.x == 0) (void)xb_add(&bar[XB_XCNT(b.x)], 1u);
    return b;
}
__device__ __forceinline__ void xcd_barrier_complete(unsigned* bar, unsigned x, unsigned& nloc, unsigned& nx) {
    const unsigned G = gridDim.x * gridDim.y * gridDim.z;
    unsigned sum, cnt, mine, sp = 0u;
    for (;;) {
        sum = 0u; cnt = 0u; mine = 0u;
#pragma unroll
        for (unsigned j = 0; j < 16; ++j) { const unsigned c = xb_ld(&bar[XB_XCNT(j)]); sum += c; cnt += (c > 0u) ? 1u : 0u; mine = (j == x) ? c : mine; }
        if (sum == G) break;
        __builtin_amdgcn_s_sleep(1);
        if ((++sp & 255u) == 0u) { if (xb_ld(&bar[XB_TMO])) break; if (sp > XB_SPIN_CAP) { atomicAdd(&bar[XB_TMO], 1u); break; } }
    }
    nloc = mine > 0u ? mine : 1u; nx = cnt > 0u ? cnt : 1u;
}
__device__ __forceinline__ void xcd_barrier(const XcdBarrier& b) {
    asm volatile("s_waitcnt vmcnt(0)" ::: "memory");
    __syncthreads();
    if (threadIdx.x == 0) {
        unsigned* bar = b.bar;
        __builtin_amdgcn_s_waitcnt(0);
        unsigned nloc = b.st[0], nx = b.st[1];
        if (nloc == 0u) { xcd_barrier_complete(bar, b.x, nloc, nx); b.st[0] = nloc; b.st[1] = nx; }
        const unsigned old = xb_add(&bar[XB_XSUB(b.x)], 1u);
        const unsigned gen = old / nloc;
        if (old + 1u == (gen + 1u) * nloc) {
            __builtin_amdgcn_fence(__ATOMIC_RELEASE, "agent");
            asm volatile("s_waitcnt vmcnt(0)" ::: "memory");
            const unsigned og = xb_add(&bar[XB_TOP], 1u);
            const unsigned tg = og / nx;
            if (og + 1u == (tg + 1u) * nx) xb_add(&bar[XB_TOPGEN], 1u);
            else XB_SPIN(xb_ld(&bar[XB_TOPGEN]) == tg, bar);
            __builtin_amdgcn_fence(__ATOMIC_ACQUIRE, "agent");
            xb_add(&bar[XB_XGEN(b.x)], 1u);
            asm volatile("s_waitcnt vmcnt(0)" ::: "memory");
        } else {
            XB_SPIN(xb_ld(&bar[XB_XGEN(b.x)]) == gen, bar);
            __builtin_amdgcn_fence(__ATOMIC_ACQUIRE, "agent");
            asm volatile("s_waitcnt vmcnt(0)" ::: "memory");
        }
    }
    __syncthreads();
}

constexpr int RING_BYTES = 131072, LDS_BYTES = 163840, MISC_OFF = LDS_BYTES - 512;
constexpr int C_ES = 0, C_ES_LD = 272, C_T = 256 * C_ES_LD  , C_WS = C_T + 77824  , C_WS_SZ = 2048;
static_assert(C_WS + 7 * C_WS_SZ <= MISC_OFF, "phase C LDS map");
constexpr int NWAVES = 8, NTHREADS = 512;

__device__ __forceinline__ void p0_transpose_item(const float* W, int K, int N, bf16_t* WT, int ldw, const float* gain, LAS unsigned char* scr, int item, int lane) {
    const int nblk = N / 64, kb = item / nblk, nb = item % nblk, k0 = 64 * kb, n0 = 64 * nb;
    const float* src = W + (size_t)k0 * N + n0 + lane;
    float v[64];
#pragma unroll
    for (int k = 0; k < 64; ++k) v[k] = __builtin_nontemporal_load(src + (size_t)k * N);
    if (gain) {
#pragma unroll
        for (int k = 0; k < 64; ++k) v[k] *= gain[k0 + k];
    }
#pragma unroll
    for (int c = 0; c < 8; ++c) { u32x4 o; o.x = pk2(v[8 * c], v[8 * c + 1]); o.y = pk2(v[8 * c + 2], v[8 * c + 3]); o.z = pk2(v[8 * c + 4], v[8 * c + 5]); o.w = pk2(v[8 * c + 6], v[8 * c + 7]);
        *(LAS u32x4*)(scr + lane * 144 + c * 16) = o; }
    LDS_WAIT(); asm volatile("" ::: "memory");
    bf16_t* dst = WT + (size_t)n0 * ldw + k0 + 8 * (lane & 7);
#pragma unroll
    for (int j = 0; j < 8; ++j) { const int r = 8 * j + (lane >> 3); const u32x4 o = *(const LAS u32x4*)(scr + r * 144 + (lane & 7) * 16); *(u32x4*)(dst + (size_t)r * ldw) = o; }
    LDS_WAIT(); asm volatile("" ::: "memory");
}

struct Args { const float* in[33]; float* out; unsigned char* ws; int ph_lo, ph_hi; };
constexpr int NPHASE = 22;

__global__ void __launch_bounds__(NTHREADS, 2) fwd_kernel(Args args) {
    extern __shared__ __attribute__((aligned(16))) unsigned char lds_raw[];
    LAS unsigned char* lds = (LAS unsigned char*)lds_raw;
    const int tid = threadIdx.x, lane = tid & 63, wave = __builtin_amdgcn_readfirstlane(tid >> 6);
    const int G = gridDim.x; const int bx = blockIdx.x; const int vcu = (G % 8 == 0) ? (bx % 8) * (G / 8) + bx / 8 : bx;
    const int gw = vcu * NWAVES + wave, NGW = G * NWAVES;
    const int gth = vcu * NTHREADS + tid, NGT = G * NTHREADS;
    unsigned char* ws = args.ws;
    unsigned* ctl = (unsigned*)(ws + WS_CTL);
    volatile LAS unsigned* MISC = (volatile LAS unsigned*)(lds + MISC_OFF);
    for (int u = tid; u < (LDS_BYTES - RING_BYTES) / 4; u += NTHREADS) ((LAS unsigned*)(lds + RING_BYTES))[u] = 0u;
    __syncthreads();
#if MK_ONE_LAUNCH
    XcdBarrier bar = xcd_barrier_post(ctl + 1024, MISC + 8);
#define GRID_BAR() xcd_barrier(bar)
#else
#define GRID_BAR() do { } while (0)
#endif
    const int lo = args.ph_lo, hi = args.ph_hi;
#ifndef PHM
#define PHM 0xFFFFFFFFu
#endif
#define IN(k) (lo <= (k) && (k) < hi)
#define INL(j) (((PHM >> (1 + (j))) & 1u) && IN(pbase + (j)))
#ifndef REPM
#define REPM 0u
#endif
#define NREP(k) (((REPM >> (k)) & 1u) ? 2 : 1)
#ifndef REPB
#define REPB 0u
#endif
#define NREPB(b) ((REPB & (b)) ? 2 : 1)
#ifndef REPP
#define REPP 0u
#endif
#define NREPP(b) ((REPP & (b)) ? 2 : 1)
#ifndef REPC
#define REPC 0u
#endif
#define NREPC(b) ((REPC & (b)) ? 2 : 1)
#define SEAM(k) do { if (IN(k) && IN((k) + 1)) GRID_BAR(); } while (0)

    bf16_t* xbdum = (bf16_t*)(ws + WS_XBDUM); float* ssqdum = (float*)(ws + WS_SSQDUM); (void)xbdum; (void)ssqdum;
    bf16_t* z = (bf16_t*)(ws + WS_Z);
    bf16_t* obr = (bf16_t*)(ws + WS_OBR);
    bf16_t* odil = (bf16_t*)(ws + WS_ODIL);
    float* lse = (float*)(ws + WS_LSE);
    float* Ebuf = (float*)(ws + WS_E);
    bf16_t* Sin = (bf16_t*)(ws + WS_SIN);
    bf16_t* gact = (bf16_t*)(ws + WS_GACT);
    bf16_t* merged = (bf16_t*)(ws + WS_MERGED);
    bf16_t* hid = (bf16_t*)(ws + WS_HID);
    bf16_t* ppb = (bf16_t*)(ws + WS_PP);

    if ((PHM & 1u) && IN(0)) for (int rep = 0; rep < NREP(0); ++rep) {
        const int GA = (G > 128) ? G - 64 : G;
        LAS unsigned char* scr = lds + wave * 16384;
        constexpr int I_IN = (D / 64) * (DIN / 64), I_GLU = 8 * 8, I_BA = 8 * 16, I_BC = 4 * 16, I_OUT = 16 * 16, I_UP = 16 * 64, I_DOWN = 64 * 16, I_PP = 4 * 16;
        constexpr int I_L = I_IN + I_GLU + 2 * I_BA + I_BC + I_OUT + I_UP + I_DOWN + I_OUT + I_PP;
        for (int rp = 0; rp < NREPP(1u); ++rp)
        if (bx < GA)
        for (int it = bx * NWAVES + wave; it < NLAYER * I_L; it += GA * NWAVES) {
            const int l = it / I_L; int r = it % I_L;
            bf16_t* wl_ = (bf16_t*)(ws + WS_W + (size_t)l * WL_BYTES);
            if (r < I_IN) { p0_transpose_item(args.in[9] + (size_t)l * D * DIN, D, DIN, wl_ + WO_IN, D, args.in[10] + l * D, scr, r, lane); continue; } r -= I_IN;
            if (r < I_GLU) { p0_transpose_item(args.in[19] + (size_t)l * 512 * 512, 512, 512, wl_ + WO_GLU, 512, nullptr, scr, r, lane); continue; } r -= I_GLU;
            if (r < I_BA) { p0_transpose_item(args.in[22] + (size_t)l * 512 * D, 512, D, wl_ + WO_BR, 1280, nullptr, scr, r, lane); continue; } r -= I_BA;
            if (r < I_BA) { p0_transpose_item(args.in[23] + (size_t)l * 512 * D, 512, D, wl_ + WO_BR + 512, 1280, nullptr, scr, r, lane); continue; } r -= I_BA;
            if (r < I_BC) { p0_transpose_item(args.in[24] + (size_t)l * 256 * D, 256, D, wl_ + WO_BR + 1024, 1280, nullptr, scr, r, lane); continue; } r -= I_BC;
            if (r < I_OUT) { p0_transpose_item(args.in[25] + (size_t)l * D * D, D, D, wl_ + WO_OUT, D, nullptr, scr, r, lane); continue; } r -= I_OUT;
            if (r < I_UP) { p0_transpose_item(args.in[27] + (size_t)l * D * DFF, D, DFF, wl_ + WO_UP, D, args.in[26] + l * D, scr, r, lane); continue; } r -= I_UP;
            if (r < I_DOWN) { p0_transpose_item(args.in[28] + (size_t)l * DFF * D, DFF, D, wl_ + WO_DOWN, DFF, nullptr, scr, r, lane); continue; } r -= I_DOWN;
            if (r < I_OUT) { p0_transpose_item(args.in[30] + (size_t)l * D * D, D, D, wl_ + WO_PGP, 1280, args.in[29] + l * D, scr, r, lane); continue; } r -= I_OUT;
            p0_transpose_item(args.in[31] + (size_t)l * PLE * D, PLE, D, wl_ + WO_PGP + 1024, 1280, nullptr, scr, r, lane);
        }
        { bf16_t* xb0 = (bf16_t*)(ws + WS_XB0); float* ssq0 = (float*)(ws + WS_SSQ0);
          for (int rp = 0; rp < NREPP(2u); ++rp)
          for (int m0 = 4 * gw; m0 < MT; m0 += 4 * NGW) {
            f32x4 v[4][4];
#pragma unroll
            for (int rr = 0; rr < 4; ++rr) { const int m = m0 + rr; const float* src = (m < MP) ? args.in[0] + (size_t)m * D : args.in[1] + (size_t)(m - MP) * D;
#pragma unroll
                for (int j = 0; j < 4; ++j) v[rr][j] = __builtin_nontemporal_load((const f32x4*)(src + 4 * lane + 256 * j)); }
#pragma unroll
            for (int rr = 0; rr < 4; ++rr) { const int m = m0 + rr; float sq = 0.f;
#pragma unroll
                for (int j = 0; j < 4; ++j) { sq += (v[rr][j][0] * v[rr][j][0] + v[rr][j][1] * v[rr][j][1]) + (v[rr][j][2] * v[rr][j][2] + v[rr][j][3] * v[rr][j][3]);
                    u32x2 w; w.x = pk2(v[rr][j][0], v[rr][j][1]); w.y = pk2(v[rr][j][2], v[rr][j][3]); *(u32x2*)(xb0 + (size_t)m * XLD + 4 * lane + 256 * j) = w; }
                sq = wave_sum(sq);
                if (lane < 16) ssq0[(size_t)m * 16 + lane] = (lane == 0) ? sq : 0.f; }
          } }
        for (int rp = 0; rp < NREPP(4u); ++rp)
#pragma unroll 4
        for (int it = gth; it < NLAYER * MT * 32; it += NGT) {
            const int l = it / (MT * 32), r = it % (MT * 32), m = r >> 5, c8 = r & 31;
            const float* src = (m < MP) ? args.in[7] + ((size_t)l * MP + m) * PLE + 8 * c8 : args.in[8] + ((size_t)l * MS + (m - MP)) * PLE + 8 * c8;
            const f32x4 a = __builtin_nontemporal_load((const f32x4*)src), b = __builtin_nontemporal_load((const f32x4*)(src + 4));
            *(u32x4*)((bf16_t*)(ws + (l ? WS_XB1 : WS_XB0)) + (size_t)m * XLD + 1024 + 8 * c8) = pack8(a, b);
        }
        for (int rp = 0; rp < NREPP(8u); ++rp)
        for (int it = (G > 128) ? bx - (G - 64) : bx; it >= 0 && it < NLAYER * 32; it += (G > 128) ? 64 : G) {
            const int l = it >> 5, g = it & 31;
            LAS float* lamp = (LAS float*)lds;
            LAS float* bbs = lamp + 17 * 64 * 2;
            LAS float* cs = bbs + 64 * 16 * 2;
            unsigned char* sl = ws + WS_SSM + (size_t)l * SL_BYTES;
            __syncthreads();
            { const int p = tid & 63, kg = tid >> 6;
                const double dt = exp((double)args.in[13][l * 32 + g]);
                const double are = args.in[11][(l * 32 + g) * 64 + p], aim = args.in[12][(l * 32 + g) * 64 + p];
                for (int k = kg; k <= 16; k += 8) { const double mag = exp(k * are * dt), ang = k * aim * dt; const float cr = (float)(mag * cos(ang)), ci = (float)(mag * sin(ang));
                    lamp[(k * 64 + p) * 2] = cr; lamp[(k * 64 + p) * 2 + 1] = ci;
                    if (k == 16) { float* LAM16 = (float*)(sl + SO_LAM16) + (g * 64 + p) * 2; LAM16[0] = cr; LAM16[1] = ci; } }
                if (kg == 1) {
                    const double mag = exp(are * dt), lr = mag * cos(aim * dt), li = mag * sin(aim * dt), den = are * are + aim * aim;
                    const double zr = ((lr - 1.0) * are + li * aim) / den, zi = (li * are - (lr - 1.0) * aim) / den;
                    float* LAM = (float*)(sl + SO_LAM) + (g * 64 + p) * 2; float* BBo = (float*)(sl + SO_BB) + (size_t)(g * 64 + p) * 32;
                    LAM[0] = (float)lr; LAM[1] = (float)li;
                    for (int h = 0; h < 16; ++h) { const double br = args.in[14][((size_t)(l * 32 + g) * 64 + p) * 16 + h], bi = args.in[15][((size_t)(l * 32 + g) * 64 + p) * 16 + h];
                        const float xr = (float)(zr * br - zi * bi), xi = (float)(zr * bi + zi * br);
                        bbs[(p * 16 + h) * 2] = xr; bbs[(p * 16 + h) * 2 + 1] = xi; BBo[h * 2] = xr; BBo[h * 2 + 1] = xi; }
                }
            }
            for (int e = tid; e < 1024; e += NTHREADS) { cs[e * 2] = args.in[16][(size_t)(l * 32 + g) * 1024 + e]; cs[e * 2 + 1] = args.in[17][(size_t)(l * 32 + g) * 1024 + e]; }
            __syncthreads();
            bf16_t* KT = (bf16_t*)(sl + SO_KT) + (size_t)g * 4096; bf16_t* GT = (bf16_t*)(sl + SO_GT) + (size_t)g * 32768; bf16_t* Ft = (bf16_t*)(sl + SO_F) + (size_t)g * 32768;
            for (int e = tid; e < 4096; e += NTHREADS) { const int lag = e >> 8, hp = (e >> 4) & 15, h = e & 15; float s = 0.f;
                for (int p = 0; p < 64; ++p) { const float lr = lamp[(lag * 64 + p) * 2], li = lamp[(lag * 64 + p) * 2 + 1], br = bbs[(p * 16 + h) * 2], bi = bbs[(p * 16 + h) * 2 + 1];
                    const float wr_ = lr * br - li * bi, wi_ = lr * bi + li * br; s += cs[(hp * 64 + p) * 2] * wr_ - cs[(hp * 64 + p) * 2 + 1] * wi_; }
                if (lag == 0 && hp == h) s += args.in[18][l * 512 + g * 16 + h];
                KT[e] = f2bf(s); }
            for (int e = tid; e < 32768; e += NTHREADS) { const int t = e >> 11, hp = (e >> 7) & 15, ri = e & 1, p = (e >> 1) & 63;
                const float lr = lamp[((t + 1) * 64 + p) * 2], li = lamp[((t + 1) * 64 + p) * 2 + 1], cr = cs[(hp * 64 + p) * 2], ci = cs[(hp * 64 + p) * 2 + 1];
                GT[e] = f2bf(ri == 0 ? (cr * lr - ci * li) : -(cr * li + ci * lr)); }
            for (int e = tid; e < 32768; e += NTHREADS) { const int ri = (e >> 8) & 1, p = e >> 9, j = (e >> 4) & 15, h = e & 15;
                const float lr = lamp[((15 - j) * 64 + p) * 2], li = lamp[((15 - j) * 64 + p) * 2 + 1], br = bbs[(p * 16 + h) * 2], bi = bbs[(p * 16 + h) * 2 + 1];
                Ft[e] = f2bf(ri == 0 ? (lr * br - li * bi) : (lr * bi + li * br)); }
        }
        __syncthreads();
    }
    SEAM(0);

    for (int l = 0; l < NLAYER; ++l) {
        const int pbase = 1 + 10 * l;
        bf16_t* wl_ = (bf16_t*)(ws + WS_W + (size_t)l * WL_BYTES);
        unsigned char* sl = ws + WS_SSM + (size_t)l * SL_BYTES;
        bf16_t* xb_cur = (bf16_t*)(ws + ((l & 1) ? WS_XB1 : WS_XB0)); bf16_t* xb_nxt = (bf16_t*)(ws + ((l & 1) ? WS_XB0 : WS_XB1));
        float* ssq_cur = (float*)(ws + ((l & 1) ? WS_SSQ1 : WS_SSQ0)); float* ssq_nxt = (float*)(ws + ((l & 1) ? WS_SSQ0 : WS_SSQ1));

        if (INL(0)) for (int rep = 0; rep < NREP(1); ++rep) { const bool dry = rep + 1 < NREP(1); (void)dry;
            const FWin f{ssq_cur, z};
            { pg8::Gemm g{xb_cur, wl_ + WO_IN, MP, DIN, D, XLD, D}; pg8::StaticOrder S; S.init(MP, DIN, G, bx); const EpiP<FWin> E{f};
              pg8::gemm_phase<EpiP<FWin>, pg8::StaticOrder, true, true>(lds, g, S, E); }
            skinny_gemm<false>(lds, xb_cur, XLD, wl_ + WO_IN, D, DIN, D, f, nullptr, true);
        }
        SEAM(pbase + 0);

        if (INL(1)) for (int rep = 0; rep < NREP(2); ++rep) { const bool dry = rep + 1 < NREP(2); (void)dry;
            int lane_o = lane; asm volatile("" : "+v"(lane_o)); const int lane = lane_o; const int tid = wave * 64 + lane;
            LAS unsigned char* wlds = lds + wave * 4608;
            const float* sinks = args.in[21] + l * 8;
            for (int rb = 0; rb < NREPB(1u); ++rb) attn_phase_wg(z, obr, odil, lse, sinks, lds, bx, G);
        }

        if (INL(2)) for (int rep = 0; rep < NREP(3); ++rep) { const bool dry = rep + 1 < NREP(3); (void)dry;
            int lane_o = lane; asm volatile("" : "+v"(lane_o)); const int lane = lane_o;
            const int g_own = vcu & 31, b_own = vcu >> 5;
            {
              const int tid = wave * 64 + lane, fr = lane & 15, fq = lane >> 4; const bf16_t* Fall = (const bf16_t*)(sl + SO_F);
              for (int i = tid; i < 4096; i += NTHREADS) { const int row = i >> 5, c = i & 31; *(LAS u32x4*)(lds + C_T + row * 528 + c * 16) = *(const u32x4*)(Fall + (size_t)g_own * 32768 + row * 256 + c * 8); }
              __syncthreads();
#pragma unroll 1
              for (int uu = 0; uu < 2; ++uu) { const int ntl = wave * 2 + uu, cl = ntl * 16 + fr, n = (b_own * 16 + ntl) * 16 + fr;
                  const bf16_t* zu = z + (size_t)(16 * n + (fq >> 1)) * DIN + 16 * g_own + 8 * (fq & 1);
                  bf16x8 ub[8];
#pragma unroll
                  for (int s = 0; s < 8; ++s) ub[s] = *(const bf16x8*)(zu + (size_t)(2 * s) * DIN);
                  const LAS unsigned char* Fl = lds + C_T + fr * 528 + 16 * fq;
#pragma unroll
                  for (int mt = 0; mt < 8; ++mt) { f32x4 acc = {0.f, 0.f, 0.f, 0.f};
#pragma unroll
                      for (int s = 0; s < 8; ++s) acc = __builtin_amdgcn_mfma_f32_16x16x32_bf16(*(const LAS bf16x8*)(Fl + mt * 16 * 528 + 64 * s), ub[s], acc, 0, 0, 0);
                      u32x2 w; w.x = pk2(acc[0], acc[1]); w.y = pk2(acc[2], acc[3]); *(LAS u32x2*)(lds + C_ES + cl * C_ES_LD + (16 * mt + 4 * fq) * 2) = w;
                      __builtin_amdgcn_sched_barrier(0); }
              }
              __syncthreads();
            }
            if (wave == 0) {
              for (int rc = 0; rc < NREPC(1u); ++rc) { const int p = lane;
                const float* L16 = (const float*)(sl + SO_LAM16) + (g_own * 64 + p) * 2; const float lr = L16[0], li = L16[1];
                float sr = 0.f, si = 0.f;
                LAS unsigned char* es = lds + C_ES + 4 * p;
                unsigned eb[2][32];
#pragma unroll
                for (int i = 0; i < 32; ++i) eb[0][i] = *(const LAS unsigned*)(es + i * C_ES_LD);
#pragma unroll
                for (int blk = 0; blk < 8; ++blk) {
                    if (blk < 7) {
#pragma unroll
                        for (int i = 0; i < 32; ++i) eb[(blk + 1) & 1][i] = *(const LAS unsigned*)(es + (32 * (blk + 1) + i) * C_ES_LD); }
#pragma unroll
                    for (int i = 0; i < 32; ++i) { const unsigned e2 = eb[blk & 1][i];
                        if (rc + 1 == NREPC(1u)) *(LAS unsigned*)(es + (32 * blk + i) * C_ES_LD) = pk2(sr, si);
                        const float nr = lr * sr - li * si + bflo(e2), ni = lr * si + li * sr + bfhi(e2); sr = nr; si = ni; }
                    __builtin_amdgcn_sched_barrier(0);
                }
                float* so = args.out + O_SSMP + (((size_t)(l * 8 + b_own) * 32 + g_own) * 64 + p) * 2; so[0] = sr; so[1] = si; }
            } else {
              const int w7 = vcu * 7 + (wave - 1), NW7 = G * 7;
              LAS unsigned char* wlds = lds + C_WS + (wave - 1) * C_WS_SZ;
              const float* sinks = args.in[21] + l * 8;
              constexpr int NDILW = MS * 3; const int NOTH = NW7 - NDILW; const bool dilw = w7 >= NOTH;
              if (dilw) { const int u = w7 - NOTH; const int b = u / 3, gi = u % 3, sh = 2 * gi, W = 128 << sh; const bf16_t* zrow = z + (size_t)(MP + b) * DIN;
                  for (int rc = 0; rc < NREPC(2u); ++rc)
                  sample_dil_unit(zrow, ZC_DIL + 768 * gi, args.in[3 + gi] + ((size_t)(l * MS + b) * W) * 512, 1 << sh, odil + ((size_t)gi * MTP + MP + b) * 256, lse + ((size_t)gi * MTP + MP + b) * 4, wlds, lane); }
              else {
              const int gth7 = w7 * 64 + lane, NGT7 = NOTH * 64;
              for (int rc = 0; rc < NREPC(4u); ++rc)
              for (int v = w7; v < MS * 8; v += NOTH) { const int sub = lane & 15, kg = lane >> 4; const int b = v >> 3, h = v & 7, hk = h >> 2; const bf16_t* zrow = z + (size_t)(MP + b) * DIN;
                    const float* cache = args.in[2] + ((size_t)(l * MS + b) * 128) * 256 + hk * 64; f32x4 o; float lg;
                    sample_attn_core(zrow, ZC_QS + 64 * h, ZC_KS + 64 * hk, ZC_VS + 64 * hk, cache, 256, 128, 1, true, sinks[h] * LOG2E, wlds, lane, o, lg);
                    if (kg == 0) { u32x2 w; w.x = pk2(o[0], o[1]); w.y = pk2(o[2], o[3]); *(u32x2*)(obr + (size_t)(MP + b) * OBR_LD + 512 + 64 * h + 4 * sub) = w; }
              }
              { const float* LAM = (const float*)(sl + SO_LAM); const float* BBt = (const float*)(sl + SO_BB);
                for (int rc = 0; rc < NREPC(8u); ++rc)
                for (int u = w7; u < 32 * (MS / 4); u += NOTH) { const int g = u & 31, b0 = 4 * (u >> 5), p = lane;
                  const float lr = LAM[(g * 64 + p) * 2], li = LAM[(g * 64 + p) * 2 + 1];
                  f32x4 bb[8];
#pragma unroll
                  for (int i = 0; i < 8; ++i) bb[i] = *(const f32x4*)(BBt + (size_t)(g * 64 + p) * 32 + 4 * i);
                  const float* cre = args.in[16] + (size_t)(l * 32 + g) * 1024 + p; const float* cim = args.in[17] + (size_t)(l * 32 + g) * 1024 + p;
                  float cr[16], ci[16];
#pragma unroll
                  for (int hp = 0; hp < 16; ++hp) { cr[hp] = cre[hp * 64]; ci[hp] = cim[hp * 64]; }
                  const float dmine = args.in[18][l * 512 + g * 16 + (lane & 15)];
                  u32x4 w0[4], w1[4]; f32x2 h0v[4];
#pragma unroll
                  for (int j = 0; j < 4; ++j) { const size_t row = MP + b0 + j; w0[j] = *(const u32x4*)(z + row * DIN + 16 * g); w1[j] = *(const u32x4*)(z + row * DIN + 16 * g + 8);
                      h0v[j] = *(const f32x2*)(args.in[6] + (((size_t)(l * MS + b0 + j) * 32 + g) * 64 + p) * 2); }
#pragma unroll
                  for (int j = 0; j < 4; ++j) { const int b = b0 + j; const size_t row = MP + b;
                    float uu[16];
                    uu[0] = bflo(w0[j].x); uu[1] = bfhi(w0[j].x); uu[2] = bflo(w0[j].y); uu[3] = bfhi(w0[j].y); uu[4] = bflo(w0[j].z); uu[5] = bfhi(w0[j].z); uu[6] = bflo(w0[j].w); uu[7] = bfhi(w0[j].w);
                    uu[8] = bflo(w1[j].x); uu[9] = bfhi(w1[j].x); uu[10] = bflo(w1[j].y); uu[11] = bfhi(w1[j].y); uu[12] = bflo(w1[j].z); uu[13] = bfhi(w1[j].z); uu[14] = bflo(w1[j].w); uu[15] = bfhi(w1[j].w);
                    float sr = lr * h0v[j][0] - li * h0v[j][1], si = lr * h0v[j][1] + li * h0v[j][0];
#pragma unroll
                    for (int i = 0; i < 8; ++i) { sr += bb[i][0] * uu[2 * i] + bb[i][2] * uu[2 * i + 1]; si += bb[i][1] * uu[2 * i] + bb[i][3] * uu[2 * i + 1]; }
                    float* so = args.out + O_SSMS + (((size_t)(l * MS + b) * 32 + g) * 64 + p) * 2; *(f32x2*)so = (f32x2){sr, si};
                    float ymine = 0.f, umine = 0.f;
#pragma unroll
                    for (int hp = 0; hp < 16; ++hp) { const float v = wave_sum(cr[hp] * sr - ci[hp] * si); if (lane == hp) { ymine = v; umine = uu[hp]; } }
                    if (lane < 16) gact[row * 512 + 16 * g + lane] = f2bf(gelu_tanh(ymine + dmine * umine));
                  }
                } }
              for (int rc = 0; rc < NREPC(16u); ++rc)
              for (int seg = 0; seg < 8; ++seg) {
                int keep, nb, bstride, first, col0, W; size_t doff;
                if (seg < 4) { keep = (seg < 2) ? 128 : (seg == 2 ? 512 : 2048); const size_t dof = (seg == 0) ? O_SWAP : (seg == 1) ? O_D1P : (seg == 2) ? O_D4P : O_D16P; nb = 8; bstride = SEQ; first = SEQ - keep;
                    col0 = (seg == 0) ? ZC_KS : ZC_DIL + 768 * (seg - 1) + 256; W = (seg == 0) ? 256 : 512; doff = dof + (size_t)l * 8 * keep * W; }
                else { const size_t dof = (seg == 4) ? O_SWAS : (seg == 5) ? O_D1S : (seg == 6) ? O_D4S : O_D16S; keep = 1; nb = MS; bstride = 1; first = MP;
                    col0 = (seg == 4) ? ZC_KS : ZC_DIL + 768 * (seg - 5) + 256; W = (seg == 4) ? 256 : 512; doff = dof + (size_t)l * MS * W; }
                const int w8 = W / 8, nitems = nb * keep * w8;
#pragma unroll 4
                for (int it = gth7; it < nitems; it += NGT7) { const int r = it / w8, cc = it % w8, b = r / keep, t = r % keep;
                    f32x4 a, c; unpack8(*(const u32x4*)(z + (size_t)(b * bstride + first + t) * DIN + col0 + 8 * cc), a, c);
                    float* dst = args.out + doff + (size_t)r * W + 8 * cc; __builtin_nontemporal_store(a, (f32x4*)dst); __builtin_nontemporal_store(c, (f32x4*)(dst + 4)); }
              }
              }
            }
            __syncthreads();
            { const int tid = wave * 64 + lane;
            const bf16_t* KTall = (const bf16_t*)(sl + SO_KT); const bf16_t* GTall = (const bf16_t*)(sl + SO_GT); const int fr = lane & 15, fq = lane >> 4;
            LAS unsigned char* gtl = lds + C_T; LAS unsigned char* ktl = lds + C_T + 256 * 272;
            { const int g = g_own, bq = b_own;
                for (int i = tid; i < 4096; i += NTHREADS) { const int row = i >> 4, c = i & 15; *(LAS u32x4*)(gtl + row * 272 + c * 16) = *(const u32x4*)(GTall + (size_t)g * 32768 + row * 128 + c * 8); }
                { const int i = tid; *(LAS u32x4*)(ktl + i * 16) = *(const u32x4*)(KTall + (size_t)g * 4096 + i * 8); }
                __syncthreads();
#pragma unroll 1
                for (int uu = 0; uu < 2; ++uu) { const int ntl = wave * 2 + uu, cl = ntl * 16 + fr, nt = bq * 16 + ntl, n = nt * 16 + fr;
                    const bf16_t* zu = z + (size_t)(16 * n + (fq >> 1)) * DIN + 16 * g + 8 * (fq & 1);
                    bf16x8 ub[8], sb[4];
#pragma unroll
                    for (int s = 0; s < 8; ++s) ub[s] = *(const bf16x8*)(zu + (size_t)(2 * s) * DIN);
#pragma unroll
                    for (int s = 0; s < 4; ++s) sb[s] = *(const LAS bf16x8*)(lds + C_ES + cl * C_ES_LD + (32 * s + 8 * fq) * 2);
                    const LAS unsigned char* KTl = ktl + fr * 32 + 16 * (fq & 1); const int e = fq >> 1;
                    bf16x8 fe[8], fo[8];
#pragma unroll
                    for (int k = 0; k < 8; ++k) { const int lage = 2 * k - e, lago = 2 * k + 1 - e;
                        bf16x8 v = *(const LAS bf16x8*)(KTl + (lage < 0 ? 0 : lage) * 512); if (lage < 0) v = (bf16x8){0, 0, 0, 0, 0, 0, 0, 0}; fe[k] = v;
                        fo[k] = *(const LAS bf16x8*)(KTl + lago * 512); }
                    const LAS unsigned char* GTl = gtl + fr * 272 + 16 * fq;
#pragma unroll
                    for (int t = 0; t < 16; ++t) { f32x4 acc = {0.f, 0.f, 0.f, 0.f};
#pragma unroll
                        for (int s = 0; s <= t / 2; ++s) acc = __builtin_amdgcn_mfma_f32_16x16x32_bf16((t & 1) ? fo[t / 2 - s] : fe[t / 2 - s], ub[s], acc, 0, 0, 0);
#pragma unroll
                        for (int s = 0; s < 4; ++s) acc = __builtin_amdgcn_mfma_f32_16x16x32_bf16(*(const LAS bf16x8*)(GTl + t * 16 * 272 + 64 * s), sb[s], acc, 0, 0, 0);
                        u32x2 w; w.x = pk2(gelu_tanh(acc[0]), gelu_tanh(acc[1])); w.y = pk2(gelu_tanh(acc[2]), gelu_tanh(acc[3]));
                        *(u32x2*)(gact + (size_t)(16 * n + t) * 512 + 16 * g + 4 * fq) = w;
                        __builtin_amdgcn_sched_barrier(0); }
                }
            }
            }
            __syncthreads();
        }
        SEAM(pbase + 2);


        if (INL(4)) for (int rep = 0; rep < NREP(5); ++rep) { const bool dry = rep + 1 < NREP(5); (void)dry;
            { int lane_o = lane; asm volatile("" : "+v"(lane_o)); const int tid = wave * 64 + lane_o;
#pragma unroll 4
            for (int it = vcu * NTHREADS + tid; it < MT * 32; it += G * NTHREADS) { const int row = it >> 5, c8 = it & 31, h = c8 >> 3;
                const float l0 = lse[(size_t)row * 4 + h], l1 = lse[((size_t)MTP + row) * 4 + h], l2 = lse[((size_t)2 * MTP + row) * 4 + h];
                const float mx = fmaxf(l0, fmaxf(l1, l2)); float w0 = __expf(l0 - mx), w1 = __expf(l1 - mx), w2 = __expf(l2 - mx); const float inv = 1.f / (w0 + w1 + w2); w0 *= inv; w1 *= inv; w2 *= inv;
                f32x4 a0, b0, a1, b1, a2, b2;
                unpack8(*(const u32x4*)(odil + (size_t)row * 256 + 8 * c8), a0, b0); unpack8(*(const u32x4*)(odil + ((size_t)MTP + row) * 256 + 8 * c8), a1, b1); unpack8(*(const u32x4*)(odil + ((size_t)2 * MTP + row) * 256 + 8 * c8), a2, b2);
                *(u32x4*)(obr + (size_t)row * OBR_LD + 1024 + 8 * c8) = pack8(a0 * w0 + a1 * w1 + a2 * w2, b0 * w0 + b1 * w1 + b2 * w2); }
            }
            const FGlu f{gact, args.in[20] + l * 512, obr};
            { pg8::Gemm g{gact, wl_ + WO_GLU, MP, 512, 512, 512, 512}; pg8::StaticOrder S; S.init(MP, 512, G, bx); const EpiP<FGlu> E{f};
              pg8::gemm_phase<EpiP<FGlu>, pg8::StaticOrder, true, true>(lds, g, S, E); }
            skinny_gemm<false>(lds, gact, 512, wl_ + WO_GLU, 512, 512, 512, f, nullptr, true);
        }
        SEAM(pbase + 4);

        if (INL(5)) for (int rep = 0; rep < NREP(6); ++rep) { const bool dry = rep + 1 < NREP(6); (void)dry;
            { const FBr f{z, merged}; pg8::Gemm g{obr, wl_ + WO_BR, MP, D, 1280, OBR_LD, 1280}; pg8::StaticOrder S; S.init(MP, D, G, bx); const EpiP<FBr> E{f};
              pg8::gemm_phase<EpiP<FBr>, pg8::StaticOrder, true, true>(lds, g, S, E); }
            skinny_branches(lds, obr, wl_ + WO_BR, z, merged, wave);
        }
        SEAM(pbase + 5);

        if (INL(6)) for (int rep = 0; rep < NREP(7); ++rep) { const bool dry = rep + 1 < NREP(7); (void)dry;
            const FRes f{xb_cur, dry ? xbdum : xb_cur}; float* ssq_w = dry ? ssqdum : ssq_cur;
            { pg8::Gemm g{merged, wl_ + WO_OUT, MP, D, D, D, D}; pg8::StaticOrder S; S.init(MP, D, G, bx); const EpiR<FRes> E{f, ssq_w};
              pg8::gemm_phase<EpiR<FRes>, pg8::StaticOrder, true, true>(lds, g, S, E); }
            skinny_gemm<true>(lds, merged, D, wl_ + WO_OUT, D, D, D, f, ssq_w);
        }
        SEAM(pbase + 6);

        if (INL(7)) for (int rep = 0; rep < NREP(8); ++rep) { const bool dry = rep + 1 < NREP(8); (void)dry;
            const FUp f{ssq_cur, hid};
            { pg8::Gemm g{xb_cur, wl_ + WO_UP, MP, DFF, D, XLD, D}; pg8::StaticOrder S; S.init(MP, DFF, G, bx); const EpiP<FUp> E{f};
              pg8::gemm_phase<EpiP<FUp>, pg8::StaticOrder, true, true>(lds, g, S, E); }
            skinny_gemm<false>(lds, xb_cur, XLD, wl_ + WO_UP, D, DFF, D, f, nullptr, true);
        }
        SEAM(pbase + 7);

        if (INL(8)) for (int rep = 0; rep < NREP(9); ++rep) { const bool dry = rep + 1 < NREP(9); (void)dry;
            const FRes f{xb_cur, dry ? xbdum : xb_cur}; float* ssq_w = dry ? ssqdum : ssq_cur;
            { pg8::Gemm g{hid, wl_ + WO_DOWN, MP, D, DFF, DFF, DFF}; pg8::StaticOrder S; S.init(MP, D, G, bx); const EpiR<FRes> E{f, ssq_w};
              pg8::gemm_phase<EpiR<FRes>, pg8::StaticOrder, true, true>(lds, g, S, E); }
            skinny_gemm<true>(lds, hid, DFF, wl_ + WO_DOWN, DFF, D, DFF, f, ssq_w);
        }
        SEAM(pbase + 8);

        if (INL(9)) for (int rep = 0; rep < NREP(10); ++rep) { const bool dry = rep + 1 < NREP(10); (void)dry;
            bf16_t* xbw = dry ? xbdum : xb_nxt; float* ssq_w = dry ? ssqdum : ssq_nxt;
            { const FPgBig f{ssq_cur, ppb, xb_cur, xbw}; pg8::Gemm g{xb_cur, wl_ + WO_PGP, MP, D, 1280, XLD, 1280}; pg8::StaticOrder S; S.init(MP, D, G, bx); const EpiR<FPgBig> E{f, ssq_w};
              pg8::gemm_phase<EpiR<FPgBig>, pg8::StaticOrder, true, true>(lds, g, S, E); }
            skinny_ple(lds, xb_cur, wl_ + WO_PGP, ssq_cur, xbw, ssq_w);
        }
        SEAM(pbase + 9);
    }

    if (((PHM >> 11) & 1u) && IN(21)) for (int rep = 0; rep < NREP(11); ++rep) { const bool dry = rep + 1 < NREP(11);
        const float* gf = args.in[32]; const bf16_t* xfin = (const bf16_t*)(ws + WS_XB0);
        for (int m = gw; m < MT; m += NGW) {
            f32x4 v[4]; float s = 0.f;
#pragma unroll
            for (int j = 0; j < 4; ++j) { const u32x2 w = *(const u32x2*)(xfin + (size_t)m * XLD + 4 * lane + 256 * j); v[j] = (f32x4){bflo(w.x), bfhi(w.x), bflo(w.y), bfhi(w.y)};
                s += (v[j][0] * v[j][0] + v[j][1] * v[j][1]) + (v[j][2] * v[j][2] + v[j][3] * v[j][3]); }
            const float rs = rsqrtf(wave_sum(s) * (1.f / D) + EPS);
            float* yr = (dry ? (float*)(ws + WS_XDUM) : args.out) + (size_t)m * D;
#pragma unroll
            for (int j = 0; j < 4; ++j) { const f32x4 gg = *(const f32x4*)(gf + 4 * lane + 256 * j); __builtin_nontemporal_store(v[j] * rs * gg, (f32x4*)(yr + 4 * lane + 256 * j)); }
        }
    }
#undef IN
#undef SEAM
}

extern "C" void kernel_launch(void* const* d_in, const int* in_sizes, int n_in, void* d_out, int out_size, void* d_ws, size_t ws_size, hipStream_t stream) {
    static int grid = 0;
    if (grid == 0) {
        if (n_in != 33 || (size_t)out_size != O_END || ws_size < (REPM ? WS_END_PROBE : WS_END)) { fprintf(stderr, "kernel_launch: unexpected shapes: n_in %d out %d (want %zu) ws %zu (want %zu)\n", n_in, out_size, (size_t)O_END, ws_size, (size_t)WS_END); grid = -1; return; }
        int dev = 0, cus = 0;
        if (hipGetDevice(&dev) != hipSuccess || hipDeviceGetAttribute(&cus, hipDeviceAttributeMultiprocessorCount, dev) != hipSuccess) { grid = -1; return; }
        if (hipFuncSetAttribute((const void*)fwd_kernel, hipFuncAttributeMaxDynamicSharedMemorySize, LDS_BYTES) != hipSuccess) { fprintf(stderr, "kernel_launch: hipFuncSetAttribute failed\n"); grid = -1; return; }
        int per_cu = 0;
        if (hipOccupancyMaxActiveBlocksPerMultiprocessor(&per_cu, (const void*)fwd_kernel, NTHREADS, LDS_BYTES) != hipSuccess || per_cu < 1) fprintf(stderr, "kernel_launch: occupancy query says %d\n", per_cu);
        (void)hipGetLastError();
        if (cus < 256) { fprintf(stderr, "kernel_launch: built for a 256-CU device (one workgroup per (sequence, SSM group)); found %d CUs\n", cus); grid = -1; return; }
        grid = 256;
    }
    if (grid < 0) return;
    (void)hipMemsetAsync((char*)d_ws + WS_CTL, 0, CTL_BYTES, stream);
    Args a{};
    for (int i = 0; i < 33; ++i) a.in[i] = (const float*)d_in[i];
    a.out = (float*)d_out; a.ws = (unsigned char*)d_ws;
#if MK_ONE_LAUNCH
    a.ph_lo = 0; a.ph_hi = NPHASE;
    hipLaunchKernelGGL(fwd_kernel, dim3(grid), dim3(NTHREADS), LDS_BYTES, stream, a);
#else
    for (int p = 0; p < NPHASE; ++p) { a.ph_lo = p; a.ph_hi = p + 1; hipLaunchKernelGGL(fwd_kernel, dim3(grid), dim3(NTHREADS), LDS_BYTES, stream, a); }
#endif
}
```

Measured before the change: 3.295 ms.

## Precompute per-row RMS scales in LDS and double-buffer skinny GEMM reductions

Adds a per-workgroup LDS table of RMSNorm reciprocal-std values, filled once per GEMM phase, so epilogues read one LDS value instead of reloading and shuffle-reducing partial sums of squares. The skinny GEMM now double-buffers its partial-sum LDS region, drops the trailing barrier, and rotates which wave does the final reduction. It also hoists SSM input loads ahead of the LDS staging barrier, replaces divisions with shifts in the cache copy, and changes unroll factors. In exchange it uses more LDS and more registers, and the barrier removal depends on the two-buffer alternation being race-free.

```diff
diff --git a/kernel.hip b/kernel.hip
--- a/kernel.hip
+++ b/kernel.hip
@@ -24,6 +24,7 @@
 constexpr int D = 1024, NBATCH = 8, SEQ = 4096, MP = NBATCH * SEQ  , MS = 128  , MT = MP + MS, MTP = 33024;
 constexpr int DIN = 6656, DFF = 4096, PLE = 256, NLAYER = 2;
 constexpr int ZC_U = 0, ZC_QS = 512, ZC_KS = 1024, ZC_VS = 1152, ZC_DIL = 1280, ZC_GATE = 3584;
+constexpr int NGRID = 256;
 constexpr int OBR_LD = 1280;
 constexpr int XLD = 1280;
 constexpr float EPS = 1e-6f;
@@ -82,7 +83,7 @@
 __host__ __device__ __forceinline__ int lds_byte(int r, int c) { const int st = (r >> 4) * 2 + (c >> 5), rr = r & 15, cc = c & 31, ob = rr * 64 + cc * 2; return st * 1024 + (ob ^ (((ob >> 9) & 1) << 5)); }
 __host__ __device__ __forceinline__ void stage_rc(int b, int& R, int& C) { const int st = b / 1024, sb = b % 1024, swz = sb ^ (((sb >> 9) & 1) << 5); R = (st >> 1) * 16 + swz / 64; C = (st & 1) * 32 + (swz % 64) / 2; }
 __host__ __device__ __forceinline__ int perm32(int rho) { const int n = rho >> 4, i = rho & 15; return 8 * (i >> 2) + 4 * n + (i & 3); }
-struct Unit { int pm, pn; };
+struct Unit { int pm, pn, ord; };
 struct Gemm { const bf16_t* A; const bf16_t* Bt; int M, N, K, lda, ldb; };
 struct StaticOrder {
     int nM, nN, nwg, G, c;
@@ -91,7 +92,7 @@
         const long L = (long)i * G + c; if (L >= nwg) return false;
         int wgid = (int)L; { const int q = nwg / NXCD, r = nwg % NXCD, xcd = wgid % NXCD, off = wgid / NXCD; wgid = (xcd < r ? xcd * (q + 1) : r * (q + 1) + (xcd - r) * q) + off; }
         const int nig = WGM * nN, gid = wgid / nig, fm = gid * WGM, gsz = (nM - fm) < WGM ? (nM - fm) : WGM;
-        u.pm = fm + ((wgid % nig) % gsz); u.pn = (wgid % nig) / gsz; return true;
+        u.pm = fm + ((wgid % nig) % gsz); u.pn = (wgid % nig) / gsz; u.ord = i; return true;
     }
     __device__ __forceinline__ void a_ready(const Unit&) const {}
     __device__ __forceinline__ void done(const Unit&) const {}
@@ -236,11 +237,13 @@
     s += __shfl_xor(s, 16); s += __shfl_xor(s, 32);
     return rsqrtf(s * (1.f / D) + EPS);
 }
-struct FWin { static constexpr bool FLUSH = false, KEEP = false; const float* ssq; bf16_t* z;
+struct FWin { static constexpr bool FLUSH = false, KEEP = false; const float* ssq; bf16_t* z; const LAS float* rtab;
     __device__ __forceinline__ float ctx(int row, int fq) const { return row_rstd(ssq, row, fq); }
+    __device__ __forceinline__ float ctxl(const pg8::Unit& u, int row, int) const { return rtab[u.ord * 256 + (row & 255)]; }
     __device__ __forceinline__ void operator()(int row, int col, float rs, f32x4 v0, f32x4 v1) const { __builtin_nontemporal_store(pack8(v0 * rs, v1 * rs), (u32x4*)(z + (size_t)row * DIN + col)); } };
 struct FGlu { static constexpr bool FLUSH = false, KEEP = false; const bf16_t* gact; const float* bias; bf16_t* obr;
     __device__ __forceinline__ float ctx(int, int) const { return 0.f; }
+    __device__ __forceinline__ float ctxl(const pg8::Unit&, int, int) const { return 0.f; }
     __device__ __forceinline__ void operator()(int row, int col, float, f32x4 v0, f32x4 v1) const {
         f32x4 g0, g1; unpack8(*(const u32x4*)(gact + (size_t)row * 512 + col), g0, g1);
         const f32x4 b0 = *(const f32x4*)(bias + col), b1 = *(const f32x4*)(bias + col + 4);
@@ -249,6 +252,7 @@
         *(u32x4*)(obr + (size_t)row * OBR_LD + col) = pack8(g0, g1); } };
 template <bool FIRST> struct FBranch { static constexpr bool FLUSH = false, KEEP = false; const bf16_t* zgate; bf16_t* merged;
     __device__ __forceinline__ float ctx(int, int) const { return 0.f; }
+    __device__ __forceinline__ float ctxl(const pg8::Unit&, int, int) const { return 0.f; }
     __device__ __forceinline__ void operator()(int row, int col, float, f32x4 v0, f32x4 v1) const {
         f32x4 g0, g1; unpack8(*(const u32x4*)(zgate + (size_t)row * DIN + col), g0, g1);
         f32x4 m0 = {0.f, 0.f, 0.f, 0.f}, m1 = {0.f, 0.f, 0.f, 0.f};
@@ -256,20 +260,23 @@
 #pragma unroll
         for (int i = 0; i < 4; ++i) { m0[i] += sigmoidf_(g0[i]) * v0[i]; m1[i] += sigmoidf_(g1[i]) * v1[i]; }
         *(u32x4*)(merged + (size_t)row * D + col) = pack8(m0, m1); } };
-struct FUp { static constexpr bool FLUSH = false, KEEP = false; const float* ssq; bf16_t* hid;
+struct FUp { static constexpr bool FLUSH = false, KEEP = false; const float* ssq; bf16_t* hid; const LAS float* rtab;
     __device__ __forceinline__ float ctx(int row, int fq) const { return row_rstd(ssq, row, fq); }
+    __device__ __forceinline__ float ctxl(const pg8::Unit& u, int row, int) const { return rtab[u.ord * 256 + (row & 255)]; }
     __device__ __forceinline__ void operator()(int row, int col, float rs, f32x4 v0, f32x4 v1) const {
 #pragma unroll
         for (int i = 0; i < 4; ++i) { float a = fmaxf(v0[i] * rs, 0.f), b = fmaxf(v1[i] * rs, 0.f); v0[i] = a * a; v1[i] = b * b; }
         __builtin_nontemporal_store(pack8(v0, v1), (u32x4*)(hid + (size_t)row * DFF + col)); } };
 struct FPp { static constexpr bool FLUSH = false, KEEP = false; bf16_t* pp;
     __device__ __forceinline__ float ctx(int, int) const { return 0.f; }
+    __device__ __forceinline__ float ctxl(const pg8::Unit&, int, int) const { return 0.f; }
     __device__ __forceinline__ void operator()(int row, int col, float, f32x4 v0, f32x4 v1) const { *(u32x4*)(pp + (size_t)row * D + col) = pack8(v0, v1); } };
 __device__ __forceinline__ float sig_ratio(float gn, float gd) {
     gn = __builtin_amdgcn_fmed3f(gn, -30.f, 30.f); gd = __builtin_amdgcn_fmed3f(gd, -30.f, 30.f);
     return (1.f + __builtin_amdgcn_exp2f(-LOG2E * gd)) * __builtin_amdgcn_rcpf(1.f + __builtin_amdgcn_exp2f(-LOG2E * gn)); }
 struct FBr { static constexpr bool FLUSH = true, KEEP = true; const bf16_t* z; bf16_t* merged;
     __device__ __forceinline__ float ctx(int, int) const { return 0.f; }
+    __device__ __forceinline__ float ctxl(const pg8::Unit&, int, int) const { return 0.f; }
     __device__ __forceinline__ bool is_flush(int t) const { return t == 8 || t == 16; }
     __device__ __forceinline__ void flush(int t, int row, int col, float, f32x4& v0, f32x4& v1) const {
         const int gc = (t == 8) ? ZC_GATE : ZC_GATE + 1024;
@@ -284,18 +291,21 @@
 __device__ __forceinline__ float sumsq8(f32x4 a, f32x4 b) { return ((a[0] * a[0] + a[1] * a[1]) + (a[2] * a[2] + a[3] * a[3])) + ((b[0] * b[0] + b[1] * b[1]) + (b[2] * b[2] + b[3] * b[3])); }
 struct FRes { static constexpr bool FLUSH = false, KEEP = false; const bf16_t* xin; bf16_t* xout;
     __device__ __forceinline__ float ctx(int, int) const { return 0.f; }
+    __device__ __forceinline__ float ctxl(const pg8::Unit&, int, int) const { return 0.f; }
     __device__ __forceinline__ float operator()(int row, int col, float, f32x4 v0, f32x4 v1) const {
         f32x4 x0, x1; unpack8(*(const u32x4*)(xin + (size_t)row * XLD + col), x0, x1); x0 += v0; x1 += v1;
         *(u32x4*)(xout + (size_t)row * XLD + col) = pack8(x0, x1); return sumsq8(x0, x1); } };
-struct FPg { static constexpr bool FLUSH = false, KEEP = false; const float* ssq; const bf16_t* pp; const bf16_t* xin; bf16_t* xout;
+struct FPg { static constexpr bool FLUSH = false, KEEP = false; const float* ssq; const bf16_t* pp; const bf16_t* xin; bf16_t* xout; const LAS float* rtab;
     __device__ __forceinline__ float ctx(int row, int fq) const { return row_rstd(ssq, row, fq); }
+    __device__ __forceinline__ float ctxl(const pg8::Unit& u, int row, int) const { return rtab[u.ord * 256 + (row & 255)]; }
     __device__ __forceinline__ float operator()(int row, int col, float rs, f32x4 v0, f32x4 v1) const {
         f32x4 p0, p1, x0, x1; unpack8(*(const u32x4*)(pp + (size_t)row * D + col), p0, p1); unpack8(*(const u32x4*)(xin + (size_t)row * XLD + col), x0, x1);
 #pragma unroll
         for (int i = 0; i < 4; ++i) { x0[i] += sigmoidf_(v0[i] * rs) * p0[i]; x1[i] += sigmoidf_(v1[i] * rs) * p1[i]; }
         *(u32x4*)(xout + (size_t)row * XLD + col) = pack8(x0, x1); return sumsq8(x0, x1); } };
-struct FPgBig { static constexpr bool FLUSH = true, KEEP = false; const float* ssq; bf16_t* gb; const bf16_t* xin; bf16_t* xout;
+struct FPgBig { static constexpr bool FLUSH = true, KEEP = false; const float* ssq; bf16_t* gb; const bf16_t* xin; bf16_t* xout; const LAS float* rtab;
     __device__ __forceinline__ float ctx(int row, int fq) const { return row_rstd(ssq, row, fq); }
+    __device__ __forceinline__ float ctxl(const pg8::Unit& u, int row, int) const { return rtab[u.ord * 256 + (row & 255)]; }
     __device__ __forceinline__ bool is_flush(int t) const { return t == 16; }
     __device__ __forceinline__ void flush(int, int row, int col, float rs, f32x4& a0, f32x4& a1) const { f32x4 v0 = a0, v1 = a1;
 #pragma unroll
@@ -311,7 +321,7 @@
 #pragma unroll
         for (int ai = 0; ai < 2; ++ai)
 #pragma unroll
-            for (int m = 0; m < 4; ++m) { const int row = u.pm * 256 + ai * 128 + wr * 64 + m * 16 + fr; const float c = f.ctx(row, fq);
+            for (int m = 0; m < 4; ++m) { const int row = u.pm * 256 + ai * 128 + wr * 64 + m * 16 + fr; const float c = f.ctxl(u, row, fq);
 #pragma unroll
                 for (int bj = 0; bj < 2; ++bj) { const int col = u.pn * 256 + bj * 128 + wc * 32 + 8 * fq;
                     if constexpr (FL) f.flush(t, row, col, c, acc[ai][bj][m][0], acc[ai][bj][m][1]); else f(row, col, c, acc[ai][bj][m][0], acc[ai][bj][m][1]); }
@@ -324,7 +334,7 @@
 #pragma unroll
         for (int ai = 0; ai < 2; ++ai)
 #pragma unroll
-            for (int m = 0; m < 4; ++m) { const int row = u.pm * 256 + ai * 128 + wr * 64 + m * 16 + fr; const float c = f.ctx(row, fq); float sq = 0.f;
+            for (int m = 0; m < 4; ++m) { const int row = u.pm * 256 + ai * 128 + wr * 64 + m * 16 + fr; const float c = f.ctxl(u, row, fq); float sq = 0.f;
 #pragma unroll
                 for (int bj = 0; bj < 2; ++bj) { const int col = u.pn * 256 + bj * 128 + wc * 32 + 8 * fq;
                     if constexpr (FL) f.flush(t, row, col, c, acc[ai][bj][m][0], acc[ai][bj][m][1]); else sq += f(row, col, c, acc[ai][bj][m][0], acc[ai][bj][m][1]); }
@@ -336,13 +346,13 @@
     __device__ __forceinline__ void flush(f32x4 (&acc)[2][2][4][2], const pg8::Unit& u, int t, int wr, int wc, int fr, int fq) const { run<true>(acc, u, t, wr, wc, fr, fq); } };
 
 template <bool RES, class F>
-__device__ __forceinline__ void skinny_gemm(LAS unsigned char* lds, const bf16_t* A, int lda, const bf16_t* Bt, int ldb, int N, int K, const F& f, float* ssq_out, bool idem = false) {
+__device__ __forceinline__ void skinny_gemm(LAS unsigned char* lds, const bf16_t* A, int lda, const bf16_t* Bt, int ldb, int N, int K, const F& f, float* ssq_out, bool idem = false, int it_lo = 0, int it_hi = 1 << 30) {
     int tid_ = threadIdx.x; asm volatile("" : "+v"(tid_));
-    const int tid = tid_, wid = __builtin_amdgcn_readfirstlane(tid >> 6), lane = tid & 63, fr = lane & 15, fq = lane >> 4;
-    const int nunits = 8 * (N / 64), G = gridDim.x, kw = K / 8;
-    LAS f32x4* part = (LAS f32x4*)lds;
-    for (int rs = 0; rs < ((REPS && idem) ? 2 : 1); ++rs)
-    for (int u = blockIdx.x; u < nunits; u += G) {
+    const int tid = tid_, wid = __builtin_amdgcn_readfirstlane(tid >> 6), lane = tid & 63, fr = lane & 15, fq = lane >> 4; (void)tid;
+    const int nunits = 8 * (N / 64), G = NGRID, kw = K / 8;
+    for (int rs = 0; rs < ((REPS && idem) ? 2 : 1); ++rs) {
+    for (int u = (int)((blockIdx.x % 8u) * (NGRID / 8) + blockIdx.x / 8u) + it_lo * G, it = it_lo; u < nunits && it < it_hi; u += G, ++it) {
+        LAS f32x4* part = (LAS f32x4*)lds + (it & 1) * (8 * 4 * 64);
         const int rt = u & 7, cg = u >> 3, row0 = MP + 16 * rt, col0 = 64 * cg;
         const bf16_t* ap = A + (size_t)(row0 + fr) * lda + wid * kw + 8 * fq;
         const bf16_t* bp[4];
@@ -358,12 +368,12 @@
 #pragma unroll
         for (int n = 0; n < 4; ++n) part[(wid * 4 + n) * 64 + lane] = acc[n];
         __syncthreads();
-        if (wid == 0) {
-#pragma unroll
-            for (int n = 0; n < 4; ++n) { f32x4 s = part[n * 64 + lane];
-#pragma unroll
-                for (int w = 1; w < 8; ++w) s += part[(w * 4 + n) * 64 + lane];
-                acc[n] = s; }
+        if (wid == (it & 7)) {
+#pragma unroll
+            for (int n = 0; n < 4; ++n) { f32x4 sacc = part[n * 64 + lane];
+#pragma unroll
+                for (int w = 1; w < 8; ++w) sacc += part[(w * 4 + n) * 64 + lane];
+                acc[n] = sacc; }
             const int row = row0 + fr; const float c = f.ctx(row, fq);
             if constexpr (RES) { float sq = 0.f;
 #pragma unroll
@@ -375,89 +385,8 @@
                 for (int gq = 0; gq < 2; ++gq) f(row, col0 + 32 * gq + 8 * fq, c, acc[2 * gq], acc[2 * gq + 1]);
             }
         }
-        __syncthreads();
-    }
-}
-
-__device__ __forceinline__ void attn_unit(const bf16_t* z, long rowbase, int dstride, int qt, int qcol, int kcol, int vcol, bf16_t* obase, int ldo, float* lsep,
-                                          bool has_sink, float sink2, LAS unsigned char* wl, int lane) {
-    const int r32 = lane & 31, hi = lane >> 5;
-    const float NEG = -__builtin_inff();
-    bf16x8 qf[4], kf[5][4];
-    { const bf16_t* zq = z + (size_t)(rowbase + (long)(32 * qt + r32) * dstride) * DIN + qcol + 8 * hi;
-#pragma unroll
-      for (int s = 0; s < 4; ++s) qf[s] = *(const bf16x8*)(zq + 16 * s); }
-#pragma unroll
-    for (int j = 0; j < 5; ++j) { const int kt = (qt - 4 + j) < 0 ? 0 : (qt - 4 + j);
-        const bf16_t* zk = z + (size_t)(rowbase + (long)(32 * kt + r32) * dstride) * DIN + kcol + 8 * hi;
-#pragma unroll
-        for (int s = 0; s < 4; ++s) kf[j][s] = *(const bf16x8*)(zk + 16 * s); }
-    f32x16 S[5];
-#pragma unroll
-    for (int j = 0; j < 5; ++j) { f32x16 acc;
-#pragma unroll
-        for (int r = 0; r < 16; ++r) acc[r] = 0.f;
-#pragma unroll
-        for (int s = 0; s < 4; ++s) acc = __builtin_amdgcn_mfma_f32_32x32x16_bf16(kf[j][s], qf[s], acc, 0, 0, 0);
-        S[j] = acc; }
-    u32x4 vr[3][4];
-    const bf16_t* zv = z + (size_t)(rowbase + (long)(lane >> 3) * dstride) * DIN + vcol + 8 * (lane & 7);
-#define LOADV(j) do { const int kt_ = (qt - 4 + (j)) < 0 ? 0 : (qt - 4 + (j)); _Pragma("unroll") for (int i = 0; i < 4; ++i) vr[(j) % 3][i] = *(const u32x4*)(zv + (size_t)((long)(32 * kt_ + 8 * i) * dstride) * DIN); } while (0)
-    LOADV(0); LOADV(1); LOADV(2);
-    float m = NEG;
-#pragma unroll
-    for (int j = 0; j < 5; ++j) { const bool tv = (qt - 4 + j) >= 0;
-#pragma unroll
-        for (int r = 0; r < 16; ++r) { const int kk = (r & 3) + 8 * (r >> 2) + 4 * hi; float v = S[j][r];
-            if (j == 0) v = (kk < r32) ? NEG : v;
-            if (j == 4) v = (kk > r32) ? NEG : v;
-            if (j < 4) v = tv ? v : NEG;
-            S[j][r] = v; m = fmaxf(m, v); } }
-    m = fmaxf(m, __shfl_xor(m, 32));
-    float m2 = m * SCL2;
-    if (has_sink) m2 = fmaxf(m2, sink2);
-    float l = 0.f;
-#pragma unroll
-    for (int j = 0; j < 5; ++j)
-#pragma unroll
-        for (int r = 0; r < 16; ++r) { const float p = __builtin_amdgcn_exp2f(__builtin_fmaf(S[j][r], SCL2, -m2)); S[j][r] = p; l += p; }
-    l += __shfl_xor(l, 32);
-    if (has_sink) l += __builtin_amdgcn_exp2f(sink2 - m2);
-    const float inv = 1.f / l;
-    f32x16 O0, O1;
-#pragma unroll
-    for (int r = 0; r < 16; ++r) { O0[r] = 0.f; O1[r] = 0.f; }
-    const int q4 = (lane & 15) >> 2, p4 = lane & 3, blk = (lane >> 4) & 1;
-    const LAS unsigned char* trb = wl + (4 * hi + q4) * 144 + (16 * blk + 4 * p4) * 2;
-#pragma unroll
-    for (int j = 0; j < 5; ++j) {
-#pragma unroll
-        for (int i = 0; i < 4; ++i) { const int c = lane + 64 * i, key = c >> 3, cc = c & 7; *(LAS u32x4*)(wl + key * 144 + cc * 16) = vr[j % 3][i]; }
-        if (j < 2) LOADV(j + 3);
-#pragma unroll
-        for (int s2 = 0; s2 < 2; ++s2) {
-            u32x4 pw; pw.x = pk2(S[j][8 * s2 + 0] * inv, S[j][8 * s2 + 1] * inv); pw.y = pk2(S[j][8 * s2 + 2] * inv, S[j][8 * s2 + 3] * inv);
-            pw.z = pk2(S[j][8 * s2 + 4] * inv, S[j][8 * s2 + 5] * inv); pw.w = pk2(S[j][8 * s2 + 6] * inv, S[j][8 * s2 + 7] * inv);
-            const bf16x8 pa = __builtin_bit_cast(bf16x8, pw);
-#pragma unroll
-            for (int dh = 0; dh < 2; ++dh) {
-                const s16x4 lo = __builtin_bit_cast(s16x4, __builtin_amdgcn_ds_read_tr16_b64_v4i16((LAS s16x4*)(trb + (16 * s2) * 144 + 64 * dh)));
-                const s16x4 hh = __builtin_bit_cast(s16x4, __builtin_amdgcn_ds_read_tr16_b64_v4i16((LAS s16x4*)(trb + (16 * s2 + 8) * 144 + 64 * dh)));
-                const bf16x8 vb = __builtin_shufflevector(lo, hh, 0, 1, 2, 3, 4, 5, 6, 7);
-                if (dh == 0) O0 = __builtin_amdgcn_mfma_f32_32x32x16_bf16(pa, vb, O0, 0, 0, 0);
-                else         O1 = __builtin_amdgcn_mfma_f32_32x32x16_bf16(pa, vb, O1, 0, 0, 0);
-            }
-        }
-    }
-#pragma unroll
-    for (int r = 0; r < 16; ++r) { const int q = (r & 3) + 8 * (r >> 2) + 4 * hi;
-        *(LAS bf16_t*)(wl + q * 144 + r32 * 2) = f2bf(O0[r]); *(LAS bf16_t*)(wl + q * 144 + 64 + r32 * 2) = f2bf(O1[r]); }
-#pragma unroll
-    for (int i = 0; i < 4; ++i) { const int c = lane + 64 * i, q = c >> 3, cc = c & 7;
-        const u32x4 v = *(const LAS u32x4*)(wl + q * 144 + cc * 16);
-        *(u32x4*)(obase + (size_t)(rowbase + (long)(32 * qt + q) * dstride) * ldo + 8 * cc) = v; }
-    if (lsep && hi == 0) lsep[(size_t)(rowbase + (long)(32 * qt + r32) * dstride) * 4] = (m2 + __builtin_amdgcn_logf(l)) * LN2;
-#undef LOADV
+    }
+    __syncthreads(); }
 }
 
 __device__ __forceinline__ void skinny_branches(LAS unsigned char* lds, const bf16_t* A  , const bf16_t* Bt  , const bf16_t* z, bf16_t* merged, int wave_) {
@@ -466,8 +395,8 @@
     const int br = wid < 3 ? 0 : (wid < 6 ? 1 : 2), wi = wid - (br == 0 ? 0 : br == 1 ? 3 : 6);
     const int s0 = br == 2 ? 32 + 4 * wi : 16 * br + (wi == 0 ? 0 : wi == 1 ? 6 : 11), s1 = br == 2 ? s0 + 4 : 16 * br + (wi == 0 ? 6 : wi == 1 ? 11 : 16);
     LAS f32x4* part = (LAS f32x4*)lds;
-    const int G = gridDim.x;
-    for (int u = blockIdx.x; u < 8 * (D / 64); u += G) {
+    const int G = NGRID;
+    for (int u = (int)((blockIdx.x % 8u) * (NGRID / 8) + blockIdx.x / 8u); u < 8 * (D / 64); u += G) {
         const int rt = u & 7, cg = u >> 3, row0 = MP + 16 * rt, col0 = 64 * cg;
         const bf16_t* ap = A + (size_t)(row0 + fr) * OBR_LD + 8 * fq;
         const bf16_t* bp[4];
@@ -505,8 +434,8 @@
     const int wid = __builtin_amdgcn_readfirstlane(tid_ >> 6), lane = tid_ & 63, fr = lane & 15, fq = lane >> 4;
     const int s0 = wid < 4 ? 5 * wid : (wid < 7 ? 20 + 4 * (wid - 4) : 32), s1 = wid < 4 ? s0 + 5 : (wid < 7 ? s0 + 4 : 40);
     LAS f32x4* part = (LAS f32x4*)lds;
-    const int G = gridDim.x;
-    for (int u = blockIdx.x; u < 8 * (D / 64); u += G) {
+    const int G = NGRID;
+    for (int u = (int)((blockIdx.x % 8u) * (NGRID / 8) + blockIdx.x / 8u); u < 8 * (D / 64); u += G) {
         const int rt = u & 7, cg = u >> 3, row0 = MP + 16 * rt, col0 = 64 * cg;
         const bf16_t* ap = A + (size_t)(row0 + fr) * XLD + 8 * fq;
         const bf16_t* bp[4];
@@ -605,8 +534,6 @@
     l += __shfl_xor(l, 32);
     if (d.has_sink) l += __builtin_amdgcn_exp2f(d.sink2 - m2);
     const float inv = __builtin_amdgcn_rcpf(l);
-    LAS float* iscr = (LAS float*)(lds + 2 * ATT_V_OFF) + wave * 32;
-    if (hi == 0) iscr[r32] = inv;
     f32x16 O0, O1;
 #pragma unroll
     for (int r = 0; r < 16; ++r) { O0[r] = 0.f; O1[r] = 0.f; }
@@ -622,16 +549,23 @@
                 const s16x4 lo = __builtin_bit_cast(s16x4, __builtin_amdgcn_ds_read_tr16_b64_v4i16((LAS s16x4*)(trb + j * 4608 + (16 * s2) * 144 + 64 * dh)));
                 const s16x4 hh = __builtin_bit_cast(s16x4, __builtin_amdgcn_ds_read_tr16_b64_v4i16((LAS s16x4*)(trb + j * 4608 + (16 * s2 + 8) * 144 + 64 * dh)));
                 const bf16x8 vb = __builtin_shufflevector(lo, hh, 0, 1, 2, 3, 4, 5, 6, 7);
-                if (dh == 0) O0 = __builtin_amdgcn_mfma_f32_32x32x16_bf16(pa, vb, O0, 0, 0, 0);
-                else         O1 = __builtin_amdgcn_mfma_f32_32x32x16_bf16(pa, vb, O1, 0, 0, 0);
+                if (dh == 0) O0 = __builtin_amdgcn_mfma_f32_32x32x16_bf16(vb, pa, O0, 0, 0, 0);
+                else         O1 = __builtin_amdgcn_mfma_f32_32x32x16_bf16(vb, pa, O1, 0, 0, 0);
             }
         }
     }
-    bf16_t* ob = d.obase + (size_t)(d.rowbase + (long)(32 * qt + 4 * hi) * d.dstride) * d.ldo + r32;
-#pragma unroll
-    for (int g4 = 0; g4 < 4; ++g4) { const f32x4 iv = *(const LAS f32x4*)(iscr + 8 * g4 + 4 * hi);
-#pragma unroll
-        for (int i = 0; i < 4; ++i) { const int r = 4 * g4 + i, q = 8 * g4 + i; bf16_t* p = ob + (size_t)((long)q * d.dstride) * d.ldo; p[0] = f2bf(O0[r] * iv[i]); p[32] = f2bf(O1[r] * iv[i]); } }
+    u32x2 o2[8];
+#pragma unroll
+    for (int g4 = 0; g4 < 4; ++g4) {
+        o2[g4].x = pk2(O0[4 * g4] * inv, O0[4 * g4 + 1] * inv); o2[g4].y = pk2(O0[4 * g4 + 2] * inv, O0[4 * g4 + 3] * inv);
+        o2[4 + g4].x = pk2(O1[4 * g4] * inv, O1[4 * g4 + 1] * inv); o2[4 + g4].y = pk2(O1[4 * g4 + 2] * inv, O1[4 * g4 + 3] * inv); }
+    unsigned char* orow = (unsigned char*)(d.obase + (size_t)(d.rowbase + (long)(32 * qt + r32) * d.dstride) * d.ldo) + 16 * hi;
+#pragma unroll
+    for (int k = 0; k < 8; k += 2) {
+        const auto rx = __builtin_amdgcn_permlane32_swap(o2[k].x, o2[k + 1].x, false, false);
+        const auto ry = __builtin_amdgcn_permlane32_swap(o2[k].y, o2[k + 1].y, false, false);
+        u32x4 w; w.x = rx[0]; w.y = ry[0]; w.z = rx[1]; w.w = ry[1];
+        *(u32x4*)(orow + 16 * k) = w; }
     if (d.lsep && hi == 0) d.lsep[(size_t)(d.rowbase + (long)(32 * qt + r32) * d.dstride) * 4] = (m2 + __builtin_amdgcn_logf(l)) * LN2;
 }
 
@@ -792,6 +726,28 @@
 static_assert(C_WS + 7 * C_WS_SZ <= MISC_OFF, "phase C LDS map");
 constexpr int NWAVES = 8, NTHREADS = 512;
 
+constexpr int RSTD_OFF = RING_BYTES;
+template <class Sched>
+__device__ __forceinline__ void fill_rstd(LAS unsigned char* lds, const float* ssq, const Sched& S) {
+    int tid_o = threadIdx.x; asm volatile("" : "+v"(tid_o));
+    LAS float* rt = (LAS float*)(lds + RSTD_OFF);
+    const int r = tid_o >> 1, hf = tid_o & 1;
+    for (int i = 0; ; i += 4) {
+        pg8::Unit u[4]; bool ok[4];
+#pragma unroll
+        for (int k = 0; k < 4; ++k) ok[k] = S.next(i + k, u[k]);
+        if (!ok[0]) break;
+        f32x4 a[4], b[4];
+#pragma unroll
+        for (int k = 0; k < 4; ++k) if (ok[k]) { const float* p = ssq + (size_t)(u[k].pm * 256 + r) * 16 + 8 * hf; a[k] = *(const f32x4*)p; b[k] = *(const f32x4*)(p + 4); }
+#pragma unroll
+        for (int k = 0; k < 4; ++k) if (ok[k]) { float sacc = ((a[k][0] + a[k][1]) + (a[k][2] + a[k][3])) + ((b[k][0] + b[k][1]) + (b[k][2] + b[k][3]));
+            sacc += __shfl_xor(sacc, 1);
+            if (hf == 0) rt[(i + k) * 256 + r] = rsqrtf(sacc * (1.f / D) + EPS); }
+    }
+    __syncthreads();
+}
+
 __device__ __forceinline__ void p0_transpose_item(const float* W, int K, int N, bf16_t* WT, int ldw, const float* gain, LAS unsigned char* scr, int item, int lane) {
     const int nblk = N / 64, kb = item / nblk, nb = item % nblk, k0 = 64 * kb, n0 = 64 * nb;
     const float* src = W + (size_t)k0 * N + n0 + lane;
@@ -819,9 +775,11 @@
     extern __shared__ __attribute__((aligned(16))) unsigned char lds_raw[];
     LAS unsigned char* lds = (LAS unsigned char*)lds_raw;
     const int tid = threadIdx.x, lane = tid & 63, wave = __builtin_amdgcn_readfirstlane(tid >> 6);
-    const int G = gridDim.x; const int bx = blockIdx.x; const int vcu = (G % 8 == 0) ? (bx % 8) * (G / 8) + bx / 8 : bx;
+    constexpr int G = NGRID;
+    if (gridDim.x != (unsigned)NGRID) return;
+    const int bx = blockIdx.x; const int vcu = (G % 8 == 0) ? (bx % 8) * (G / 8) + bx / 8 : bx;
     const int gw = vcu * NWAVES + wave, NGW = G * NWAVES;
-    const int gth = vcu * NTHREADS + tid, NGT = G * NTHREADS;
+    const int NGT = G * NTHREADS;
     unsigned char* ws = args.ws;
     unsigned* ctl = (unsigned*)(ws + WS_CTL);
     volatile LAS unsigned* MISC = (volatile LAS unsigned*)(lds + MISC_OFF);
@@ -870,6 +828,7 @@
     bf16_t* ppb = (bf16_t*)(ws + WS_PP);
 
     if ((PHM & 1u) && IN(0)) for (int rep = 0; rep < NREP(0); ++rep) {
+        int tid_o = threadIdx.x; asm volatile("" : "+v"(tid_o)); const int tid = tid_o, lane = tid_o & 63, gth = vcu * NTHREADS + tid_o;
         const int GA = (G > 128) ? G - 64 : G;
         LAS unsigned char* scr = lds + wave * 16384;
         constexpr int I_IN = (D / 64) * (DIN / 64), I_GLU = 8 * 8, I_BA = 8 * 16, I_BC = 4 * 16, I_OUT = 16 * 16, I_UP = 16 * 64, I_DOWN = 64 * 16, I_PP = 4 * 16;
@@ -965,33 +924,37 @@
         float* ssq_cur = (float*)(ws + ((l & 1) ? WS_SSQ1 : WS_SSQ0)); float* ssq_nxt = (float*)(ws + ((l & 1) ? WS_SSQ0 : WS_SSQ1));
 
         if (INL(0)) for (int rep = 0; rep < NREP(1); ++rep) { const bool dry = rep + 1 < NREP(1); (void)dry;
-            const FWin f{ssq_cur, z};
-            { pg8::Gemm g{xb_cur, wl_ + WO_IN, MP, DIN, D, XLD, D}; pg8::StaticOrder S; S.init(MP, DIN, G, bx); const EpiP<FWin> E{f};
+            const FWin f{ssq_cur, z, (const LAS float*)(lds + RSTD_OFF)};
+            { pg8::Gemm g{xb_cur, wl_ + WO_IN, MP, DIN, D, XLD, D}; pg8::StaticOrder S; S.init(MP, DIN, G, bx); fill_rstd(lds, ssq_cur, S); const EpiP<FWin> E{f};
               pg8::gemm_phase<EpiP<FWin>, pg8::StaticOrder, true, true>(lds, g, S, E); }
             skinny_gemm<false>(lds, xb_cur, XLD, wl_ + WO_IN, D, DIN, D, f, nullptr, true);
         }
         SEAM(pbase + 0);
 
         if (INL(1)) for (int rep = 0; rep < NREP(2); ++rep) { const bool dry = rep + 1 < NREP(2); (void)dry;
-            int lane_o = lane; asm volatile("" : "+v"(lane_o)); const int lane = lane_o; const int tid = wave * 64 + lane;
+            int tid_o = threadIdx.x; asm volatile("" : "+v"(tid_o)); const int lane = tid_o & 63; const int tid = tid_o;
             LAS unsigned char* wlds = lds + wave * 4608;
             const float* sinks = args.in[21] + l * 8;
             for (int rb = 0; rb < NREPB(1u); ++rb) attn_phase_wg(z, obr, odil, lse, sinks, lds, bx, G);
         }
 
         if (INL(2)) for (int rep = 0; rep < NREP(3); ++rep) { const bool dry = rep + 1 < NREP(3); (void)dry;
-            int lane_o = lane; asm volatile("" : "+v"(lane_o)); const int lane = lane_o;
+            int tid_o = threadIdx.x; asm volatile("" : "+v"(tid_o)); const int lane = tid_o & 63;
             const int g_own = vcu & 31, b_own = vcu >> 5;
             {
               const int tid = wave * 64 + lane, fr = lane & 15, fq = lane >> 4; const bf16_t* Fall = (const bf16_t*)(sl + SO_F);
+              bf16x8 ubq[2][8];
+#pragma unroll
+              for (int uu = 0; uu < 2; ++uu) { const int n = (b_own * 16 + wave * 2 + uu) * 16 + fr; const bf16_t* zu = z + (size_t)(16 * n + (fq >> 1)) * DIN + 16 * g_own + 8 * (fq & 1);
+#pragma unroll
+                  for (int s = 0; s < 8; ++s) ubq[uu][s] = *(const bf16x8*)(zu + (size_t)(2 * s) * DIN); }
               for (int i = tid; i < 4096; i += NTHREADS) { const int row = i >> 5, c = i & 31; *(LAS u32x4*)(lds + C_T + row * 528 + c * 16) = *(const u32x4*)(Fall + (size_t)g_own * 32768 + row * 256 + c * 8); }
               __syncthreads();
-#pragma unroll 1
-              for (int uu = 0; uu < 2; ++uu) { const int ntl = wave * 2 + uu, cl = ntl * 16 + fr, n = (b_own * 16 + ntl) * 16 + fr;
-                  const bf16_t* zu = z + (size_t)(16 * n + (fq >> 1)) * DIN + 16 * g_own + 8 * (fq & 1);
+#pragma unroll
+              for (int uu = 0; uu < 2; ++uu) { const int ntl = wave * 2 + uu, cl = ntl * 16 + fr;
                   bf16x8 ub[8];
 #pragma unroll
-                  for (int s = 0; s < 8; ++s) ub[s] = *(const bf16x8*)(zu + (size_t)(2 * s) * DIN);
+                  for (int s = 0; s < 8; ++s) ub[s] = ubq[uu][s];
                   const LAS unsigned char* Fl = lds + C_T + fr * 528 + 16 * fq;
 #pragma unroll
                   for (int mt = 0; mt < 8; ++mt) { f32x4 acc = {0.f, 0.f, 0.f, 0.f};
@@ -1076,9 +1039,9 @@
                     col0 = (seg == 0) ? ZC_KS : ZC_DIL + 768 * (seg - 1) + 256; W = (seg == 0) ? 256 : 512; doff = dof + (size_t)l * 8 * keep * W; }
                 else { const size_t dof = (seg == 4) ? O_SWAS : (seg == 5) ? O_D1S : (seg == 6) ? O_D4S : O_D16S; keep = 1; nb = MS; bstride = 1; first = MP;
                     col0 = (seg == 4) ? ZC_KS : ZC_DIL + 768 * (seg - 5) + 256; W = (seg == 4) ? 256 : 512; doff = dof + (size_t)l * MS * W; }
-                const int w8 = W / 8, nitems = nb * keep * w8;
+                const int w8 = W / 8, nitems = nb * keep * w8, w8s = (W == 256) ? 5 : 6, ks = (keep == 1) ? 0 : (keep == 128) ? 7 : (keep == 512) ? 9 : 11;
 #pragma unroll 4
-                for (int it = gth7; it < nitems; it += NGT7) { const int r = it / w8, cc = it % w8, b = r / keep, t = r % keep;
+                for (int it = gth7; it < nitems; it += NGT7) { const int r = it >> w8s, cc = it & (w8 - 1), b = r >> ks, t = r & (keep - 1);
                     f32x4 a, c; unpack8(*(const u32x4*)(z + (size_t)(b * bstride + first + t) * DIN + col0 + 8 * cc), a, c);
                     float* dst = args.out + doff + (size_t)r * W + 8 * cc; __builtin_nontemporal_store(a, (f32x4*)dst); __builtin_nontemporal_store(c, (f32x4*)(dst + 4)); }
               }
@@ -1089,15 +1052,19 @@
             const bf16_t* KTall = (const bf16_t*)(sl + SO_KT); const bf16_t* GTall = (const bf16_t*)(sl + SO_GT); const int fr = lane & 15, fq = lane >> 4;
             LAS unsigned char* gtl = lds + C_T; LAS unsigned char* ktl = lds + C_T + 256 * 272;
             { const int g = g_own, bq = b_own;
+                bf16x8 ubq[2][8];
+#pragma unroll
+                for (int uu = 0; uu < 2; ++uu) { const int n = (bq * 16 + wave * 2 + uu) * 16 + fr; const bf16_t* zu = z + (size_t)(16 * n + (fq >> 1)) * DIN + 16 * g + 8 * (fq & 1);
+#pragma unroll
+                    for (int s = 0; s < 8; ++s) ubq[uu][s] = *(const bf16x8*)(zu + (size_t)(2 * s) * DIN); }
                 for (int i = tid; i < 4096; i += NTHREADS) { const int row = i >> 4, c = i & 15; *(LAS u32x4*)(gtl + row * 272 + c * 16) = *(const u32x4*)(GTall + (size_t)g * 32768 + row * 128 + c * 8); }
                 { const int i = tid; *(LAS u32x4*)(ktl + i * 16) = *(const u32x4*)(KTall + (size_t)g * 4096 + i * 8); }
                 __syncthreads();
-#pragma unroll 1
+#pragma unroll
                 for (int uu = 0; uu < 2; ++uu) { const int ntl = wave * 2 + uu, cl = ntl * 16 + fr, nt = bq * 16 + ntl, n = nt * 16 + fr;
-                    const bf16_t* zu = z + (size_t)(16 * n + (fq >> 1)) * DIN + 16 * g + 8 * (fq & 1);
                     bf16x8 ub[8], sb[4];
 #pragma unroll
-                    for (int s = 0; s < 8; ++s) ub[s] = *(const bf16x8*)(zu + (size_t)(2 * s) * DIN);
+                    for (int s = 0; s < 8; ++s) ub[s] = ubq[uu][s];
 #pragma unroll
                     for (int s = 0; s < 4; ++s) sb[s] = *(const LAS bf16x8*)(lds + C_ES + cl * C_ES_LD + (32 * s + 8 * fq) * 2);
                     const LAS unsigned char* KTl = ktl + fr * 32 + 16 * (fq & 1); const int e = fq >> 1;
@@ -1125,8 +1092,8 @@
 
 
         if (INL(4)) for (int rep = 0; rep < NREP(5); ++rep) { const bool dry = rep + 1 < NREP(5); (void)dry;
-            { int lane_o = lane; asm volatile("" : "+v"(lane_o)); const int tid = wave * 64 + lane_o;
-#pragma unroll 4
+            { int tid_o = threadIdx.x; asm volatile("" : "+v"(tid_o)); const int tid = tid_o;
+#pragma unroll 2
             for (int it = vcu * NTHREADS + tid; it < MT * 32; it += G * NTHREADS) { const int row = it >> 5, c8 = it & 31, h = c8 >> 3;
                 const float l0 = lse[(size_t)row * 4 + h], l1 = lse[((size_t)MTP + row) * 4 + h], l2 = lse[((size_t)2 * MTP + row) * 4 + h];
                 const float mx = fmaxf(l0, fmaxf(l1, l2)); float w0 = __expf(l0 - mx), w1 = __expf(l1 - mx), w2 = __expf(l2 - mx); const float inv = 1.f / (w0 + w1 + w2); w0 *= inv; w1 *= inv; w2 *= inv;
@@ -1157,8 +1124,8 @@
         SEAM(pbase + 6);
 
         if (INL(7)) for (int rep = 0; rep < NREP(8); ++rep) { const bool dry = rep + 1 < NREP(8); (void)dry;
-            const FUp f{ssq_cur, hid};
-            { pg8::Gemm g{xb_cur, wl_ + WO_UP, MP, DFF, D, XLD, D}; pg8::StaticOrder S; S.init(MP, DFF, G, bx); const EpiP<FUp> E{f};
+            const FUp f{ssq_cur, hid, (const LAS float*)(lds + RSTD_OFF)};
+            { pg8::Gemm g{xb_cur, wl_ + WO_UP, MP, DFF, D, XLD, D}; pg8::StaticOrder S; S.init(MP, DFF, G, bx); fill_rstd(lds, ssq_cur, S); const EpiP<FUp> E{f};
               pg8::gemm_phase<EpiP<FUp>, pg8::StaticOrder, true, true>(lds, g, S, E); }
             skinny_gemm<false>(lds, xb_cur, XLD, wl_ + WO_UP, D, DFF, D, f, nullptr, true);
         }
@@ -1174,7 +1141,7 @@
 
         if (INL(9)) for (int rep = 0; rep < NREP(10); ++rep) { const bool dry = rep + 1 < NREP(10); (void)dry;
             bf16_t* xbw = dry ? xbdum : xb_nxt; float* ssq_w = dry ? ssqdum : ssq_nxt;
-            { const FPgBig f{ssq_cur, ppb, xb_cur, xbw}; pg8::Gemm g{xb_cur, wl_ + WO_PGP, MP, D, 1280, XLD, 1280}; pg8::StaticOrder S; S.init(MP, D, G, bx); const EpiR<FPgBig> E{f, ssq_w};
+            { const FPgBig f{ssq_cur, ppb, xb_cur, xbw, (const LAS float*)(lds + RSTD_OFF)}; pg8::Gemm g{xb_cur, wl_ + WO_PGP, MP, D, 1280, XLD, 1280}; pg8::StaticOrder S; S.init(MP, D, G, bx); fill_rstd(lds, ssq_cur, S); const EpiR<FPgBig> E{f, ssq_w};
               pg8::gemm_phase<EpiR<FPgBig>, pg8::StaticOrder, true, true>(lds, g, S, E); }
             skinny_ple(lds, xb_cur, wl_ + WO_PGP, ssq_cur, xbw, ssq_w);
         }
@@ -1182,6 +1149,7 @@
     }
 
     if (((PHM >> 11) & 1u) && IN(21)) for (int rep = 0; rep < NREP(11); ++rep) { const bool dry = rep + 1 < NREP(11);
+        int tid_o = threadIdx.x; asm volatile("" : "+v"(tid_o)); const int lane = tid_o & 63;
         const float* gf = args.in[32]; const bf16_t* xfin = (const bf16_t*)(ws + WS_XB0);
         for (int m = gw; m < MT; m += NGW) {
             f32x4 v[4]; float s = 0.f;
```

Result: faster. 3.185 ms (-3.4%).
